# Performance work log

Hardware: AMD Instinct MI355X
Metric: run time of the kernel (lower is better)

Reference implementation:

```python
"""One inference step of a hybrid diffusion / flow-matching backbone (DEPTH layers).

Each layer: adaLN-modulated sandwich-RMSNorm token-mixer sub-layer with two parallel
branches on the same normalised input, (A) an order-2 Hyena long convolution with
two-sided implicit filters and (B) bidirectional multi-scale retention in chunkwise
recurrent form, merged by per-channel sigmoid gates and one output projection;
then an adaLN-modulated sandwich-RMSNorm ConvFFN (gated MLP with a centred width-3
depthwise conv between up-projection and activation).

Group (i): context tokens x_prompt (BATCH, SEQ, D_MODEL), modulated by c_ctx (D_MODEL,),
read only context tokens. Group (ii): latent tokens x_sample (DEC_BATCH, DEC_SEQ, D_MODEL),
modulated by c (DEC_BATCH, D_MODEL); their retention scans (one per direction) start from
the cached final context-scan states state_ret.

Inputs (cache): state_ret (DEC_BATCH, DEPTH, 2, N_RET_HEADS, RET_HEAD_DIM, RET_HEAD_DIM)
  axis 2 = direction (0 forward, 1 backward); matrix = sum_m gamma^(dist) k_m v_m^T.
Returns tuple:
  y_prompt      (BATCH, SEQ, D_MODEL)
  y_sample      (DEC_BATCH, DEC_SEQ, D_MODEL)
  new_state_ret (BATCH, DEPTH, 2, N_RET_HEADS, RET_HEAD_DIM, RET_HEAD_DIM)
"""
import math
import jax
import jax.numpy as jnp
from jax import lax

D_MODEL = 2048
BATCH = 32
SEQ = 256
DEPTH = 1
DEC_BATCH = 2
DEC_SEQ = 1024

GRID_W = 64
D_HY = 1024
HY_ORDER = 2
HY_BANDS = 16
HY_EMB = 1 + 2 * HY_BANDS
HY_FILTER_HIDDEN = 64
HY_DECAY_FAST = 0.3
HY_DECAY_SLOW = 1.5
HY_DECAY_TARGET = 1e-2
N_RET_HEADS = 8
RET_HEAD_DIM = 128
D_RET = N_RET_HEADS * RET_HEAD_DIM
RET_CHUNK = 128
ROPE_BASE = 10000.0
ROPE_FREQS = RET_HEAD_DIM // 4
D_FF = 5632
N_IN = 3 * D_HY + 4 * D_RET + 2 * D_MODEL
RMS_EPS = 1e-6
GN_EPS = 1e-5
FILTER_EPS = 1e-6
F32 = jnp.float32


def rmsnorm(x, g):
    xf = x.astype(F32)
    y = xf * lax.rsqrt(jnp.mean(xf * xf, axis=-1, keepdims=True) + RMS_EPS)
    return (y * g.astype(F32)).astype(x.dtype)


def dwconv3(x, w):
    xp = jnp.pad(x, ((0, 0), (1, 1), (0, 0)))
    return xp[:, :-2] * w[0] + xp[:, 1:-1] * w[1] + xp[:, 2:] * w[2]


def rope_2d(L):
    ROWS = L // GRID_W
    row = jnp.repeat(jnp.arange(ROWS), GRID_W).astype(F32)
    col = jnp.tile(jnp.arange(GRID_W), ROWS).astype(F32)
    inv = ROPE_BASE ** (-jnp.arange(ROPE_FREQS, dtype=F32) / ROPE_FREQS)
    ang = jnp.concatenate([row[:, None] * inv, col[:, None] * inv], axis=-1)
    return jnp.cos(ang), jnp.sin(ang)


def apply_rope(x, cos, sin):
    half = x.shape[-1] // 2
    x1, x2 = x[..., :half], x[..., half:]
    c = cos[None, :, None, :]
    s = sin[None, :, None, :]
    return jnp.concatenate([x1 * c - x2 * s, x2 * c + x1 * s], axis=-1)


def hyena_filter_fft(L, w1, b1, w2, b2, w3, b3, freq, decay):
    n = jnp.arange(L, dtype=F32)
    t = n / L
    f = jnp.linspace(1e-4, HY_BANDS - 1, HY_BANDS, dtype=F32)
    w = 2.0 * math.pi * n / L
    z = jnp.concatenate([t[:, None], jnp.cos(w[:, None] * f), jnp.sin(w[:, None] * f)], axis=-1)
    fr = freq.astype(F32)
    h = jnp.sin(fr[0] * (z @ w1.astype(F32) + b1.astype(F32)))
    h = jnp.sin(fr[1] * (h @ w2.astype(F32) + b2.astype(F32)))
    h = (h @ w3.astype(F32) + b3.astype(F32)).reshape(L, 2, HY_ORDER, D_HY)
    h = h * jnp.exp(-t[:, None, None, None] * jnp.abs(decay.astype(F32))[None])
    h_fwd, h_bwd = h[:, 0], h[:, 1]
    k = jnp.concatenate([h_fwd, jnp.zeros((1, HY_ORDER, D_HY), F32), h_bwd[1:][::-1]], axis=0)
    k = k / (jnp.sum(jnp.abs(k), axis=0, keepdims=True) + FILTER_EPS)
    return jnp.fft.rfft(k, axis=0)


def fftconv(u, kf, bias):
    L = u.shape[1]
    uf = jnp.fft.rfft(u, n=2 * L, axis=1)
    y = jnp.fft.irfft(uf * kf[None], n=2 * L, axis=1)[:, :L]
    return y + u * bias


def ret_chunk_scan(q, k, v, gamma, state0):
    B, L, H, _ = q.shape
    DV = v.shape[-1]
    C = RET_CHUNK
    N = L // C
    log_g = jnp.log(gamma)
    idx = jnp.arange(C, dtype=F32)
    diff = idx[:, None] - idx[None, :]
    intra = jnp.where(diff[None] >= 0, jnp.exp(log_g[:, None, None] * jnp.maximum(diff, 0.0)[None]), 0.0)
    xi = jnp.exp(log_g[None, :] * (idx[:, None] + 1.0))
    zeta = jnp.exp(log_g[None, :] * (C - 1.0 - idx)[:, None])
    chunk_decay = jnp.exp(log_g * C)

    def chunks(a):
        return a.reshape(B, N, C, H, a.shape[-1]).transpose(1, 0, 2, 3, 4)

    def step(R, qkv):
        qc, kc, vc = qkv
        s = jnp.einsum('bihd,bjhd->bhij', qc, kc) * intra[None]
        o = jnp.einsum('bhij,bjhe->bihe', s, vc) + jnp.einsum('bihd,bhde->bihe', qc, R) * xi[None, :, :, None]
        R = R * chunk_decay[None, :, None, None] + jnp.einsum('bjhd,bjhe->bhde', kc * zeta[None, :, :, None], vc)
        return R, o

    R, o = lax.scan(step, state0, (chunks(q), chunks(k), chunks(v)))
    return o.transpose(1, 0, 2, 3, 4).reshape(B, L, H, DV), R


def token_mixer(h, rope, state0, w_in, hy_short_w, hy_w1, hy_b1, hy_w2, hy_b2, hy_w3, hy_b3,
                hy_freq, hy_decay, hy_bias, ret_decay_logit, ret_gn, w_br_hy, w_br_ret, w_out):
    dt = h.dtype
    B, L, _ = h.shape
    proj = h @ w_in
    o_ret = 3 * D_HY
    o_gate = o_ret + 4 * D_RET
    hy = dwconv3(proj[..., :o_ret], hy_short_w).astype(F32)
    x1, x2, v_h = jnp.split(hy, 3, axis=-1)
    kf = hyena_filter_fft(L, hy_w1, hy_b1, hy_w2, hy_b2, hy_w3, hy_b3, hy_freq, hy_decay)
    hb = hy_bias.astype(F32)
    z = x1 * fftconv(v_h, kf[:, 0], hb[0])
    y_hy = x2 * fftconv(z, kf[:, 1], hb[1])
    q, k, v, g = jnp.split(proj[..., o_ret:o_gate].astype(F32), 4, axis=-1)
    q = q.reshape(B, L, N_RET_HEADS, RET_HEAD_DIM)
    k = k.reshape(B, L, N_RET_HEADS, RET_HEAD_DIM)
    v = v.reshape(B, L, N_RET_HEADS, RET_HEAD_DIM)
    if rope is not None:
        q = apply_rope(q, rope[0], rope[1])
        k = apply_rope(k, rope[0], rope[1])
    k = k * RET_HEAD_DIM ** -0.5
    gamma = jax.nn.sigmoid(ret_decay_logit.astype(F32))
    s0 = state0.astype(F32)
    o_f, r_f = ret_chunk_scan(q, k, v, gamma[0], s0[:, 0])
    o_b, r_b = ret_chunk_scan(q[:, ::-1], k[:, ::-1], v[:, ::-1], gamma[1], s0[:, 1])
    o = o_f + o_b[:, ::-1]
    mu = jnp.mean(o, axis=-1, keepdims=True)
    var = jnp.mean(jnp.square(o - mu), axis=-1, keepdims=True)
    o = ((o - mu) * lax.rsqrt(var + GN_EPS)).reshape(B, L, D_RET) * ret_gn.astype(F32)
    y_ret = o * jax.nn.silu(g)
    g_hy, g_ret = jnp.split(jax.nn.sigmoid(proj[..., o_gate:].astype(F32)), 2, axis=-1)
    merged = (g_hy * (y_hy.astype(dt) @ w_br_hy).astype(F32)
              + g_ret * (y_ret.astype(dt) @ w_br_ret).astype(F32))
    out = merged.astype(dt) @ w_out
    return out.astype(dt), jnp.stack([r_f, r_b], axis=1)


def block(x, mod, rope, state0, norms, mixer_p, ffn_p):
    g_pre_m, g_post_m, g_pre_f, g_post_f = norms
    ffn_w_up, ffn_conv, ffn_w_down = ffn_p
    mod = mod.astype(x.dtype)
    shift_m, scale_m, gate_m, shift_f, scale_f, gate_f = jnp.split(mod, 6, axis=-1)
    h = rmsnorm(x, g_pre_m) * (1.0 + scale_m) + shift_m
    m, st = token_mixer(h, rope, state0, *mixer_p)
    x = x + (gate_m * rmsnorm(m, g_post_m)).astype(x.dtype)
    h = rmsnorm(x, g_pre_f) * (1.0 + scale_f) + shift_f
    u = dwconv3(h @ ffn_w_up, ffn_conv)
    a, b = jnp.split(u, 2, axis=-1)
    f = (jax.nn.gelu(a, approximate=True) * b) @ ffn_w_down
    x = x + (gate_f * rmsnorm(f, g_post_f)).astype(x.dtype)
    return x, st


def setup_inputs(seed: int = 0) -> dict:
    key = jax.random.key(seed)
    ks = jax.random.split(key, 40)

    def nrm(k, shape, scale):
        return jax.random.normal(k, shape, jnp.float32) * scale

    hy_rates = jnp.abs(jnp.linspace(math.log(HY_DECAY_TARGET) / HY_DECAY_FAST,
                                    math.log(HY_DECAY_TARGET) / HY_DECAY_SLOW, D_HY, dtype=jnp.float32))
    gam = 1.0 - 2.0 ** (-5.0 - jnp.arange(N_RET_HEADS, dtype=jnp.float32))
    ret_logit = jnp.log(gam) - jnp.log1p(-gam)
    FH = HY_FILTER_HIDDEN
    return {
        'x_prompt': nrm(ks[0], (BATCH, SEQ, D_MODEL), 1.0),
        'x_sample': nrm(ks[1], (DEC_BATCH, DEC_SEQ, D_MODEL), 1.0),
        'state_ret': nrm(ks[2], (DEC_BATCH, DEPTH, 2, N_RET_HEADS, RET_HEAD_DIM, RET_HEAD_DIM), 0.5),
        'c': nrm(ks[3], (DEC_BATCH, D_MODEL), 1.0),
        'c_ctx': nrm(ks[4], (D_MODEL,), 1.0),
        'w_ada': nrm(ks[5], (DEPTH, D_MODEL, 6 * D_MODEL), 0.5 * D_MODEL ** -0.5),
        'b_ada': nrm(ks[6], (DEPTH, 6 * D_MODEL), 0.02),
        'norm_pre_mix': 1.0 + nrm(ks[7], (DEPTH, D_MODEL), 0.05),
        'norm_post_mix': 1.0 + nrm(ks[8], (DEPTH, D_MODEL), 0.05),
        'norm_pre_ffn': 1.0 + nrm(ks[9], (DEPTH, D_MODEL), 0.05),
        'norm_post_ffn': 1.0 + nrm(ks[10], (DEPTH, D_MODEL), 0.05),
        'w_in': nrm(ks[11], (DEPTH, D_MODEL, N_IN), D_MODEL ** -0.5),
        'hy_short_w': nrm(ks[12], (DEPTH, 3, 3 * D_HY), 3 ** -0.5),
        'hy_w1': nrm(ks[13], (DEPTH, HY_EMB, FH), HY_EMB ** -0.5),
        'hy_b1': nrm(ks[14], (DEPTH, FH), 0.1),
        'hy_w2': nrm(ks[15], (DEPTH, FH, FH), FH ** -0.5),
        'hy_b2': nrm(ks[16], (DEPTH, FH), 0.1),
        'hy_w3': nrm(ks[17], (DEPTH, FH, 2 * HY_ORDER * D_HY), FH ** -0.5),
        'hy_b3': nrm(ks[18], (DEPTH, 2 * HY_ORDER * D_HY), 0.02),
        'hy_freq': 1.0 + nrm(ks[19], (DEPTH, 2, FH), 0.1),
        'hy_decay': hy_rates * (1.0 + nrm(ks[20], (DEPTH, 2, HY_ORDER, D_HY), 0.05)),
        'hy_bias': nrm(ks[21], (DEPTH, HY_ORDER, D_HY), 0.1),
        'ret_decay_logit': ret_logit + nrm(ks[22], (DEPTH, 2, N_RET_HEADS), 0.01),
        'ret_gn': 1.0 + nrm(ks[23], (DEPTH, D_RET), 0.05),
        'w_br_hy': nrm(ks[24], (DEPTH, D_HY, D_MODEL), D_HY ** -0.5),
        'w_br_ret': nrm(ks[25], (DEPTH, D_RET, D_MODEL), D_RET ** -0.5),
        'w_out': nrm(ks[26], (DEPTH, D_MODEL, D_MODEL), D_MODEL ** -0.5),
        'ffn_w_up': nrm(ks[27], (DEPTH, D_MODEL, 2 * D_FF), D_MODEL ** -0.5),
        'ffn_conv': nrm(ks[28], (DEPTH, 3, 2 * D_FF), 3 ** -0.5),
        'ffn_w_down': nrm(ks[29], (DEPTH, D_FF, D_MODEL), D_FF ** -0.5),
    }


def reference(x_prompt, x_sample, state_ret, c, c_ctx, w_ada, b_ada, norm_pre_mix, norm_post_mix,
              norm_pre_ffn, norm_post_ffn, w_in, hy_short_w, hy_w1, hy_b1, hy_w2, hy_b2, hy_w3, hy_b3,
              hy_freq, hy_decay, hy_bias, ret_decay_logit, ret_gn, w_br_hy, w_br_ret, w_out,
              ffn_w_up, ffn_conv, ffn_w_down):
    zero_state = jnp.zeros((x_prompt.shape[0], 2, N_RET_HEADS, RET_HEAD_DIM, RET_HEAD_DIM), F32)
    rope = rope_2d(x_sample.shape[1])
    x_p = x_prompt
    x_s = x_sample
    states = []
    for l in range(DEPTH):
        mixer_p = (w_in[l], hy_short_w[l], hy_w1[l], hy_b1[l], hy_w2[l], hy_b2[l], hy_w3[l], hy_b3[l],
                   hy_freq[l], hy_decay[l], hy_bias[l], ret_decay_logit[l], ret_gn[l],
                   w_br_hy[l], w_br_ret[l], w_out[l])
        norms = (norm_pre_mix[l], norm_post_mix[l], norm_pre_ffn[l], norm_post_ffn[l])
        ffn_p = (ffn_w_up[l], ffn_conv[l], ffn_w_down[l])
        mod_ctx = (jax.nn.silu(c_ctx) @ w_ada[l] + b_ada[l])[None, None, :]
        mod_lat = (jax.nn.silu(c) @ w_ada[l] + b_ada[l])[:, None, :]
        x_p, st = block(x_p, mod_ctx, None, zero_state, norms, mixer_p, ffn_p)
        x_s, _ = block(x_s, mod_lat, rope, state_ret[:, l], norms, mixer_p, ffn_p)
        states.append(st)
    new_state_ret = jnp.stack(states, axis=1)
    return (x_p, x_s, new_state_ret)
```

## Files before the change

### kernel.hip

```cpp
#include <hip/hip_runtime.h>
#include <cstdio>
#include <cstdint>

#ifndef MK_N_LAUNCHES
#define MK_N_LAUNCHES 1
#endif

#define LAS __attribute__((address_space(3)))
#define GAS __attribute__((address_space(1)))
typedef unsigned short bf16_t;
typedef short bf16x8 __attribute__((ext_vector_type(8)));
typedef float f32x4 __attribute__((ext_vector_type(4)));
typedef float f32x2 __attribute__((ext_vector_type(2)));
typedef float f32x16 __attribute__((ext_vector_type(16)));
typedef unsigned u32x4 __attribute__((ext_vector_type(4)));
typedef unsigned u32x2 __attribute__((ext_vector_type(2)));

constexpr int DM = 2048, TP = 8192, TSM = 2048, TT = 10240, LP = 256, LS = 1024;
constexpr int NIN = 11264, DHY = 1024, NH = 8, HD = 128, DFF = 5632;
constexpr int NPJ = 8192;
constexpr int O_Q = 0, O_K = 1024, O_V = 2048, O_G = 3072, O_GHY = 4096, O_GRET = 6144;
constexpr int NWAVES = 8, NTHREADS = 512;

constexpr size_t MiB = 1u << 20;
constexpr size_t WS_CTL = 0, CTL_ZERO_BYTES = 1 * MiB;
constexpr size_t WS_MODP = 1 * MiB;
constexpr size_t WS_MODC = 1 * MiB + 512 * 1024;
constexpr int CW_ADA = 2048;
enum { MC_AM = 0, MC_BM, MC_GM, MC_AF, MC_BF, MC_GF };
constexpr size_t WS_R1 = 6 * MiB;
constexpr size_t WS_R2 = 46 * MiB;
constexpr size_t WS_X1T = 46 * MiB, WS_X2T = 66 * MiB, WS_VT = 276 * MiB;
constexpr size_t WS_WOUT = 86 * MiB, WS_WBRH = 94 * MiB, WS_WBRR = 98 * MiB;
constexpr size_t WS_PROJ = 116 * MiB;
constexpr size_t WS_WUP = 336 * MiB, WS_WDOWN = 380 * MiB, WS_END = 402 * MiB;
constexpr size_t WS_ACT2 = 116 * MiB, WS_FSLAB = 226 * MiB, WS_UE = 292 * MiB;
constexpr size_t OUT_WIN = 0, OUT_F256 = 44 * MiB, OUT_F1024 = 48 * MiB, OUT_STATE = 80 * MiB;
constexpr int CW_BAR = 4096;

typedef __bf16 bf16v2 __attribute__((ext_vector_type(2)));
__device__ __forceinline__ unsigned pk2(float lo, float hi) { const f32x2 v = {lo, hi}; return __builtin_bit_cast(unsigned, __builtin_convertvector(v, bf16v2)); }
__device__ __forceinline__ unsigned f2bf(float f) { return pk2(f, 0.f) & 0xffffu; }
__device__ __forceinline__ float bflo(unsigned w) { return __builtin_bit_cast(float, w << 16); }
__device__ __forceinline__ float bfhi(unsigned w) { return __builtin_bit_cast(float, w & 0xffff0000u); }
__device__ __forceinline__ float bf2f(bf16_t b) { return __builtin_bit_cast(float, ((unsigned)b) << 16); }
__device__ __forceinline__ f32x4 bf4(u32x2 w) { return (f32x4){bflo(w.x), bfhi(w.x), bflo(w.y), bfhi(w.y)}; }
__device__ __forceinline__ float sigmoidf_(float x) { return 1.0f / (1.0f + __expf(-x)); }

namespace pg8 {
constexpr int BM = 256, BK = 64, HALF = 128, HTB = HALF * BK * 2, STAGE_BYTES = 8 * HTB, NXCD = 8, WGM = 8;
__host__ __device__ __forceinline__ int lds_byte(int r, int c) { const int st = (r >> 4) * 2 + (c >> 5), rr = r & 15, cc = c & 31, ob = rr * 64 + cc * 2; return st * 1024 + (ob ^ (((ob >> 9) & 1) << 5)); }
__host__ __device__ __forceinline__ void stage_rc(int b, int& R, int& C) { const int st = b / 1024, sb = b % 1024, swz = sb ^ (((sb >> 9) & 1) << 5); R = (st >> 1) * 16 + swz / 64; C = (st & 1) * 32 + (swz % 64) / 2; }
__host__ __device__ __forceinline__ int perm32(int rho) { const int n = rho >> 4, i = rho & 15; return 8 * (i >> 2) + 4 * n + (i & 3); }

struct Unit { int pm, pn, sub, kt0, nkt, part; };
struct Gemm { const bf16_t* A0; const bf16_t* A1; const bf16_t* B0; const bf16_t* B1; int M, N, K;
    __device__ __forceinline__ const char* a(int s) const { return (const char*)(s ? A1 : A0); } __device__ __forceinline__ const char* b(int s) const { return (const char*)(s ? B1 : B0); } };

struct Order {
    int nM, nN, nwg, G, c, nsub, ktu; int vc2 = -1;
    __device__ __forceinline__ void init(int M, int N, int K, int G_, int c_, int nsub_) { nM = M / BM; nN = N / BM; nwg = nM * nN; G = G_; c = c_; nsub = nsub_; ktu = K / BK; }
    __device__ __forceinline__ bool next(int i, Unit& u) const {
        const int ii = i / nsub; u.sub = i - ii * nsub; u.kt0 = 0; u.nkt = ktu; u.part = 0;
        const long L = (ii == 1 && vc2 >= 0) ? (long)G + vc2 : (long)ii * G + c; if (L >= nwg) return false;
        int wgid = (int)L; { const int q = nwg / NXCD, r = nwg % NXCD, xcd = wgid % NXCD, off = wgid / NXCD; wgid = (xcd < r ? xcd * (q + 1) : r * (q + 1) + (xcd - r) * q) + off; }
        const int nig = WGM * nN, gid = wgid / nig, fm = gid * WGM, gsz = (nM - fm) < WGM ? (nM - fm) : WGM;
        u.pm = fm + ((wgid % nig) % gsz); u.pn = (wgid % nig) / gsz; return true;
    }
};

struct TwoRoundOrder {
    int ktu, vc; bool ok;
    __device__ __forceinline__ void init(int M, int N, int K, int G, int vc_) { ktu = K / BK; vc = vc_; ok = (G == 256 && M == 10240 && N == 2048 && (ktu % 8) == 0); }
    __device__ __forceinline__ bool next(int i, Unit& u) const {
        const int x = vc >> 5, j = vc & 31; u.sub = 0;
        if (i == 0) { u.pm = 8 * (x >> 1) + (j & 7); u.pn = 4 * (x & 1) + (j >> 3); u.kt0 = 0; u.nkt = ktu; u.part = 0; return true; }
        if (i == 1) { const int q = x & 3; u.pm = 32 + (j & 7); u.pn = 4 * (x >> 2) + (j >> 3); u.kt0 = q * (ktu >> 2); u.nkt = ktu >> 2; u.part = q; return true; }
        return false;
    }
};
__device__ __forceinline__ unsigned cvt_pk_bf16(float lo, float hi) { unsigned r; asm volatile("v_cvt_pk_bf16_f32 %0, %1, %2" : "=v"(r) : "v"(lo), "v"(hi)); return r; }

struct EpiF32 {
    static constexpr bool PERM = false, SWAP = false;
    float* C; int ldc; size_t slab;
    __device__ __forceinline__ bool keep(const Unit&) const { return false; }
    __device__ __forceinline__ void operator()(f32x4 (&acc)[2][2][4][2], const Unit& u, int wr, int wc, int fr, int fq) const {
        const int row0 = u.pm * BM + wr * 64 + fr, col0 = u.pn * BM + wc * 32 + 4 * fq;
        float* Cp = u.part == 0 ? C : C + slab + (size_t)(u.part - 1) * 2048 * ldc - (size_t)8192 * ldc;
#pragma unroll
        for (int ai = 0; ai < 2; ++ai)
#pragma unroll
            for (int m = 0; m < 4; ++m) { float* rowp = Cp + (size_t)(row0 + ai * HALF + m * 16) * ldc + col0;
#pragma unroll
                for (int bj = 0; bj < 2; ++bj)
#pragma unroll
                    for (int n = 0; n < 2; ++n) *(f32x4*)(rowp + bj * HALF + n * 16) = acc[ai][bj][m][n]; }
    }
};
struct EpiBf16 {
    static constexpr bool PERM = true, SWAP = false;
    bf16_t* O; int ldc; size_t slab;
    __device__ __forceinline__ bool keep(const Unit&) const { return false; }
    __device__ __forceinline__ void operator()(f32x4 (&acc)[2][2][4][2], const Unit& u, int wr, int wc, int fr, int fq) const {
        const int row0 = u.pm * BM + wr * 64 + fr, col0 = u.pn * BM + wc * 32 + 8 * fq;
        bf16_t* Op = u.part == 0 ? O : O + slab + (size_t)(u.part - 1) * 2048 * ldc - (size_t)8192 * ldc;
#pragma unroll
        for (int ai = 0; ai < 2; ++ai)
#pragma unroll
            for (int m = 0; m < 4; ++m) { bf16_t* rowp = Op + (size_t)(row0 + ai * HALF + m * 16) * ldc + col0;
#pragma unroll
                for (int bj = 0; bj < 2; ++bj) { const f32x4 v0 = acc[ai][bj][m][0], v1 = acc[ai][bj][m][1];
                    u32x4 w; w.x = cvt_pk_bf16(v0[0], v0[1]); w.y = cvt_pk_bf16(v0[2], v0[3]); w.z = cvt_pk_bf16(v1[0], v1[1]); w.w = cvt_pk_bf16(v1[2], v1[3]);
                    *(u32x4*)(rowp + bj * HALF) = w; } }
    }
};
__device__ __forceinline__ float dpp_ror1(float x) { return __builtin_bit_cast(float, __builtin_amdgcn_update_dpp(0, __builtin_bit_cast(int, x), 0x121, 0xF, 0xF, false)); }
__device__ __forceinline__ float dpp_ror15(float x) { return __builtin_bit_cast(float, __builtin_amdgcn_update_dpp(0, __builtin_bit_cast(int, x), 0x12F, 0xF, 0xF, false)); }
__device__ __forceinline__ float gelu_gate(float a, float b) { const float u = 1.5957691216057308f * (a + 0.044715f * a * a * a); return a * __builtin_amdgcn_rcpf(1.0f + __expf(-u)) * b; }
struct EpiGate {
    static constexpr bool PERM = true, SWAP = false;
    bf16_t* ACT; bf16_t* UE; const float* cw;
    __device__ __forceinline__ bool keep(const Unit&) const { return false; }
    __device__ __forceinline__ void operator()(f32x4 (&acc)[2][2][4][2], const Unit& u, int wr, int wc, int fr, int fq) const {
        const int colh = u.pn * HALF + wc * 32 + 8 * fq;
#pragma unroll
        for (int ai = 0; ai < 2; ++ai) { const int strip = 2 * ai + wr;
            if (fr < 2 || fr >= 14) { const int m = fr < 2 ? 0 : 3, w = fr < 2 ? fr : fr - 12;
                bf16_t* ue = UE + ((size_t)((u.pm * 4 + strip) * 4 + w) * 2) * DFF + colh;
#pragma unroll
                for (int bj = 0; bj < 2; ++bj) { const f32x4 v0 = m == 0 ? acc[ai][bj][0][0] : acc[ai][bj][3][0], v1 = m == 0 ? acc[ai][bj][0][1] : acc[ai][bj][3][1];
                    u32x4 q; q.x = cvt_pk_bf16(v0[0], v0[1]); q.y = cvt_pk_bf16(v0[2], v0[3]); q.z = cvt_pk_bf16(v1[0], v1[1]); q.w = cvt_pk_bf16(v1[2], v1[3]); *(u32x4*)(ue + (size_t)bj * DFF) = q; } } }
        unsigned pk[2][4][2];
#pragma unroll
        for (int n = 0; n < 2; ++n) {
            f32x4 wa[3], wb[3];
#pragma unroll
            for (int k = 0; k < 3; ++k) { wa[k] = *(const f32x4*)(cw + k * (2 * DFF) + colh + 4 * n); wb[k] = *(const f32x4*)(cw + k * (2 * DFF) + DFF + colh + 4 * n); }
#pragma unroll
            for (int ai = 0; ai < 2; ++ai) {
                float o[4][4];
#pragma unroll
                for (int j = 0; j < 4; ++j) {
                    float ua[4], ub[4];
#pragma unroll
                    for (int bj = 0; bj < 2; ++bj) {
                        float R[4], L[4];
#pragma unroll
                        for (int m = 0; m < 4; ++m) { R[m] = dpp_ror1(acc[ai][bj][m][n][j]); L[m] = dpp_ror15(acc[ai][bj][m][n][j]); }
#pragma unroll
                        for (int m = 0; m < 4; ++m) { const float up = fr == 0 ? (m > 0 ? R[m > 0 ? m - 1 : 0] : 0.f) : R[m], dn = fr == 15 ? (m < 3 ? L[m < 3 ? m + 1 : 3] : 0.f) : L[m];
                            const float cv = (bj == 0 ? wa[0][j] : wb[0][j]) * up + (bj == 0 ? wa[1][j] : wb[1][j]) * acc[ai][bj][m][n][j] + (bj == 0 ? wa[2][j] : wb[2][j]) * dn;
                            if (bj == 0) ua[m] = cv; else ub[m] = cv; } }
#pragma unroll
                    for (int m = 0; m < 4; ++m) o[m][j] = gelu_gate(ua[m], ub[m]);
                }
#pragma unroll
                for (int m = 0; m < 4; ++m) { pk[ai][m][0] = n == 0 ? cvt_pk_bf16(o[m][0], o[m][1]) : pk[ai][m][0]; pk[ai][m][1] = n == 0 ? cvt_pk_bf16(o[m][2], o[m][3]) : pk[ai][m][1];
                    if (n == 1) { const bool edge = (m == 0 && fr == 0) || (m == 3 && fr == 15);
                        u32x4 q; q.x = pk[ai][m][0]; q.y = pk[ai][m][1]; q.z = cvt_pk_bf16(o[m][0], o[m][1]); q.w = cvt_pk_bf16(o[m][2], o[m][3]);
                        if (!edge) *(u32x4*)(ACT + (size_t)(u.pm * BM + ai * HALF + wr * 64 + m * 16 + fr) * DFF + colh) = q; } }
            }
        }
    }
};
struct EpiHyT {
    static constexpr bool PERM = false, SWAP = true;
    bf16_t* x1t; bf16_t* x2t; bf16_t* vt;
    __device__ __forceinline__ bool keep(const Unit&) const { return false; }
    __device__ __forceinline__ void operator()(f32x4 (&acc)[2][2][4][2], const Unit& u, int wr, int wc, int fr, int fq) const {
        const int ten = u.pn >> 2; bf16_t* pt = ten == 2 ? vt : x1t + (size_t)ten * ((size_t)DHY * TT);
        const int ch0 = (u.pn & 3) * BM + wc * 32 + fr, tok0 = u.pm * BM + wr * 64 + 4 * fq;
#pragma unroll
        for (int bj = 0; bj < 2; ++bj)
#pragma unroll
            for (int n = 0; n < 2; ++n) { bf16_t* cp = pt + (size_t)(ch0 + bj * HALF + n * 16) * TT + tok0;
#pragma unroll
                for (int ai = 0; ai < 2; ++ai)
#pragma unroll
                    for (int m = 0; m < 4; ++m) { const f32x4 v = acc[ai][bj][m][n]; u32x2 w; w.x = cvt_pk_bf16(v[0], v[1]); w.y = cvt_pk_bf16(v[2], v[3]); *(u32x2*)(cp + ai * HALF + m * 16) = w; } }
    }
};
struct EpiMerge {
    static constexpr bool PERM = true, SWAP = false;
    bf16_t* O; const bf16_t* proj;
    __device__ __forceinline__ bool keep(const Unit& u) const { return u.sub == 0; }
    static __device__ __forceinline__ f32x4 rcp4(const f32x4 v) { f32x4 r; r.x = __builtin_amdgcn_rcpf(v.x); r.y = __builtin_amdgcn_rcpf(v.y); r.z = __builtin_amdgcn_rcpf(v.z); r.w = __builtin_amdgcn_rcpf(v.w); return r; }
    static __device__ __forceinline__ f32x4 enlo(const u32x4 g) { f32x4 r; r.x = __expf(-fminf(fmaxf(bflo(g.x), -30.f), 30.f)); r.y = __expf(-fminf(fmaxf(bfhi(g.x), -30.f), 30.f)); r.z = __expf(-fminf(fmaxf(bflo(g.y), -30.f), 30.f)); r.w = __expf(-fminf(fmaxf(bfhi(g.y), -30.f), 30.f)); return r; }
    static __device__ __forceinline__ f32x4 enhi(const u32x4 g) { f32x4 r; r.x = __expf(-fminf(fmaxf(bflo(g.z), -30.f), 30.f)); r.y = __expf(-fminf(fmaxf(bfhi(g.z), -30.f), 30.f)); r.z = __expf(-fminf(fmaxf(bflo(g.w), -30.f), 30.f)); r.w = __expf(-fminf(fmaxf(bfhi(g.w), -30.f), 30.f)); return r; }
    __device__ __forceinline__ void operator()(f32x4 (&acc)[2][2][4][2], const Unit& u, int wr, int wc, int fr, int fq) const {
        const int row0 = u.pm * BM + wr * 64 + fr, col0 = u.pn * BM + wc * 32 + 8 * fq;
        if (u.sub == 0) {
#pragma unroll
            for (int ai = 0; ai < 2; ++ai)
#pragma unroll
                for (int m = 0; m < 4; ++m) { const size_t row = (size_t)(row0 + ai * HALF + m * 16); const bf16_t* prow = proj + row * NPJ + col0;
#pragma unroll
                    for (int bj = 0; bj < 2; ++bj) {
                        const u32x4 gb = *(const u32x4*)(prow + O_GRET + bj * HALF), ga = *(const u32x4*)(prow + O_GHY + bj * HALF);
                        const f32x4 b0 = enlo(gb), b1 = enhi(gb), a0 = enlo(ga), a1 = enhi(ga);
                        acc[ai][bj][m][0] = acc[ai][bj][m][0] * ((1.0f + b0) * rcp4(1.0f + a0));
                        acc[ai][bj][m][1] = acc[ai][bj][m][1] * ((1.0f + b1) * rcp4(1.0f + a1)); } }
        } else {
#pragma unroll
            for (int ai = 0; ai < 2; ++ai)
#pragma unroll
                for (int m = 0; m < 4; ++m) { const size_t row = (size_t)(row0 + ai * HALF + m * 16); const bf16_t* prow = proj + row * NPJ + col0;
#pragma unroll
                    for (int bj = 0; bj < 2; ++bj) {
                        const u32x4 gb = *(const u32x4*)(prow + O_GRET + bj * HALF);
                        const f32x4 b0 = enlo(gb), b1 = enhi(gb);
                        const f32x4 v0 = acc[ai][bj][m][0] * rcp4(1.0f + b0), v1 = acc[ai][bj][m][1] * rcp4(1.0f + b1);
                        u32x4 w; w.x = cvt_pk_bf16(v0[0], v0[1]); w.y = cvt_pk_bf16(v0[2], v0[3]); w.z = cvt_pk_bf16(v1[0], v1[1]); w.w = cvt_pk_bf16(v1[2], v1[3]);
                        *(u32x4*)(O + row * DM + col0 + bj * HALF) = w; } }
        }
    }
};

template <class Epi, class Sched>
__device__ __forceinline__ void gemm_phase(LAS unsigned char* lds, const Gemm g, const Sched& S, const Epi& E) {
    int tid = threadIdx.x; asm volatile("" : "+v"(tid));
    const int wid = __builtin_amdgcn_readfirstlane(tid >> 6), lane = tid & 63, wr = wid >> 2, wc = wid & 3, fr = lane & 15, fq = lane >> 4;
    const int K = g.K;
    unsigned voffA[2], voffB[2];
#pragma unroll
    for (int i = 0; i < 2; ++i) { int R, C; stage_rc(tid * 16 + i * 8192, R, C); const int Rb = Epi::PERM ? ((R & ~31) + perm32(R & 31)) : R;
        voffA[i] = (unsigned)(R * K + C) * 2u; voffB[i] = (unsigned)(Rb * K + C) * 2u; }
    const size_t kstep = (size_t)(BK * 2);
    const size_t hstep = (size_t)HALF * K * 2;
    const size_t tstep = 2 * hstep;
    const unsigned ldsw = (unsigned)wid * 1024u;
    const int aoff = lds_byte(wr * 64 + fr, fq * 8), boff = lds_byte(wc * 32 + fr, fq * 8);
#define PG8_SA(b, h) (((b) * 2 + (h)) * HTB)
#define PG8_SB(b, h) ((4 + (b) * 2 + (h)) * HTB)
#define PG8_STAGE(bufoff, gbase, voff) do { _Pragma("unroll") for (int _i = 0; _i < 2; ++_i) \
        __builtin_amdgcn_global_load_lds((const unsigned*)((const char*)(gbase) + (voff)[_i]), (LAS unsigned*)(lds + (bufoff) + ldsw + _i * 8192), 16, 0, 0); } while (0)
#define PG8_LDA(dst, b, h) do { _Pragma("unroll") for (int m = 0; m < 4; ++m) _Pragma("unroll") for (int k = 0; k < 2; ++k) dst[m][k] = *(const LAS bf16x8*)(lds + PG8_SA(b, h) + aoff + m * 2048 + k * 1024); } while (0)
#define PG8_LDB(dst, b, h) do { _Pragma("unroll") for (int n = 0; n < 2; ++n) _Pragma("unroll") for (int k = 0; k < 2; ++k) dst[n][k] = *(const LAS bf16x8*)(lds + PG8_SB(b, h) + boff + n * 2048 + k * 1024); } while (0)
#define PG8_MMA(ai, bj, At, Bt) do { __builtin_amdgcn_s_setprio(1); _Pragma("unroll") for (int m = 0; m < 4; ++m) _Pragma("unroll") for (int n = 0; n < 2; ++n) _Pragma("unroll") for (int k = 0; k < 2; ++k) \
        acc[ai][bj][m][n] = Epi::SWAP ? __builtin_amdgcn_mfma_f32_16x16x32_bf16(At[m][k], Bt[n][k], acc[ai][bj][m][n], 0, 0, 0) : __builtin_amdgcn_mfma_f32_16x16x32_bf16(Bt[n][k], At[m][k], acc[ai][bj][m][n], 0, 0, 0); __builtin_amdgcn_s_setprio(0); } while (0)
#define PG8_WAIT_V(n) asm volatile("s_waitcnt vmcnt(" #n ")" ::: "memory")
#define PG8_WAIT_L(n) asm volatile("s_waitcnt lgkmcnt(" #n ")" ::: "memory")
#define PG8_BAR __builtin_amdgcn_s_barrier()
#define PG8_SCHED __builtin_amdgcn_sched_barrier(0)
    Unit cur, nxt; int ui = 0;
    if (!S.next(0, cur)) return;
    f32x4 acc[2][2][4][2];
#pragma unroll
    for (int a = 0; a < 2; ++a)
#pragma unroll
        for (int b = 0; b < 2; ++b)
#pragma unroll
            for (int m = 0; m < 4; ++m)
#pragma unroll
                for (int n = 0; n < 2; ++n) acc[a][b][m][n] = (f32x4){0.f, 0.f, 0.f, 0.f};
    bf16x8 At[4][2], B0[2][2], B1[2][2];
    const char* cA = g.a(cur.sub) + (size_t)cur.pm * tstep + (size_t)cur.kt0 * kstep; const char* cB = g.b(cur.sub) + (size_t)cur.pn * tstep + (size_t)cur.kt0 * kstep;
    PG8_STAGE(PG8_SB(0, 0), cB, voffB); PG8_STAGE(PG8_SB(0, 1), cB + hstep, voffB); PG8_STAGE(PG8_SA(0, 0), cA, voffA); PG8_STAGE(PG8_SA(0, 1), cA + hstep, voffA);
    if (wr == 1) PG8_BAR;
    PG8_WAIT_V(2); PG8_BAR;
    PG8_STAGE(PG8_SB(1, 0), cB + kstep, voffB); PG8_STAGE(PG8_SA(1, 0), cA + kstep, voffA); PG8_STAGE(PG8_SB(1, 1), cB + hstep + kstep, voffB);
    PG8_WAIT_V(6); PG8_BAR;
    for (;;) {
        const bool has_next = S.next(ui + 1, nxt);
        const char* nA = has_next ? g.a(nxt.sub) + (size_t)nxt.pm * tstep + (size_t)nxt.kt0 * kstep : cA; const char* nB = has_next ? g.b(nxt.sub) + (size_t)nxt.pn * tstep + (size_t)nxt.kt0 * kstep : cB;
        const int nt = cur.nkt;
        for (int t = 0; t < nt; t += 2) {
            const bool last = (t == nt - 2);
            const char* a1 = cA + (size_t)(t + 1) * kstep;
            const char* a2 = last ? nA : cA + (size_t)(t + 2) * kstep; const char* b2 = last ? nB : cB + (size_t)(t + 2) * kstep;
            const char* a3 = a2 + kstep; const char* b3 = b2 + kstep;
            PG8_LDB(B0, 0, 0); PG8_LDB(B1, 0, 1); PG8_SCHED; PG8_LDA(At, 0, 0); PG8_STAGE(PG8_SA(1, 1), a1 + hstep, voffA);
            PG8_WAIT_V(8); PG8_WAIT_L(0); PG8_BAR; PG8_MMA(0, 0, At, B0); PG8_MMA(0, 1, At, B1); PG8_BAR; PG8_SCHED;
            PG8_LDA(At, 0, 1); PG8_STAGE(PG8_SB(0, 0), b2, voffB); PG8_STAGE(PG8_SB(0, 1), b2 + hstep, voffB); PG8_STAGE(PG8_SA(0, 0), a2, voffA);
            PG8_WAIT_V(8); PG8_WAIT_L(0); PG8_BAR; PG8_MMA(1, 0, At, B0); PG8_MMA(1, 1, At, B1); PG8_BAR; PG8_SCHED;
            PG8_LDB(B0, 1, 0); PG8_LDB(B1, 1, 1); PG8_SCHED; PG8_LDA(At, 1, 0); PG8_STAGE(PG8_SA(0, 1), a2 + hstep, voffA);
            PG8_WAIT_V(8); PG8_WAIT_L(0); PG8_BAR; PG8_MMA(0, 0, At, B0); PG8_MMA(0, 1, At, B1); PG8_BAR; PG8_SCHED;
            PG8_LDA(At, 1, 1); PG8_STAGE(PG8_SB(1, 0), b3, voffB); PG8_STAGE(PG8_SB(1, 1), b3 + hstep, voffB); PG8_STAGE(PG8_SA(1, 0), a3, voffA);
            PG8_WAIT_V(8); PG8_WAIT_L(0); PG8_BAR; PG8_MMA(1, 0, At, B0); PG8_MMA(1, 1, At, B1); PG8_BAR; PG8_SCHED;
        }
        if (wr == 0) PG8_BAR;
        E(acc, cur, wr, wc, fr, fq);
        if (!has_next) break;
        if (!E.keep(cur)) {
#pragma unroll
            for (int a = 0; a < 2; ++a)
#pragma unroll
                for (int b = 0; b < 2; ++b)
#pragma unroll
                    for (int m = 0; m < 4; ++m)
#pragma unroll
                        for (int n = 0; n < 2; ++n) acc[a][b][m][n] = (f32x4){0.f, 0.f, 0.f, 0.f};
        }
        cur = nxt; cA = nA; cB = nB; ++ui;
        if (wr == 1) PG8_BAR;
    }
    PG8_WAIT_V(0);
    PG8_BAR;
#undef PG8_SA
#undef PG8_SB
#undef PG8_STAGE
#undef PG8_LDA
#undef PG8_LDB
#undef PG8_MMA
#undef PG8_WAIT_V
#undef PG8_WAIT_L
#undef PG8_BAR
#undef PG8_SCHED
}
}

#define XB_TMO      128
#define XB_XCNT(j)  (256  + 64 * (j))
#define XB_XSUB(j)  (1280 + 64 * (j))
#define XB_XGEN(j)  (2304 + 64 * (j))
#define XB_TOP      3328
#define XB_TOPGEN   3392
#define XCD_BAR_WORDS 3456
#define XB_SPIN_CAP (1u << 20)
__device__ __forceinline__ unsigned xb_ld(unsigned* p)              { return __hip_atomic_load(p, __ATOMIC_RELAXED, __HIP_MEMORY_SCOPE_AGENT); }
__device__ __forceinline__ unsigned xb_add(unsigned* p, unsigned v) { return __hip_atomic_fetch_add(p, v, __ATOMIC_RELAXED, __HIP_MEMORY_SCOPE_AGENT); }
__device__ __forceinline__ unsigned xb_xcc_id() { return (unsigned)__builtin_amdgcn_s_getreg((3 << 11) | 20) & 0xFu; }
#define XB_SPIN(cond, bar) do { unsigned _sp = 0; while (cond) { __builtin_amdgcn_s_sleep(1); \
    if ((++_sp & 255u) == 0u) { if (xb_ld(&(bar)[XB_TMO])) break; if (_sp > XB_SPIN_CAP) { atomicAdd(&(bar)[XB_TMO], 1u); break; } } } } while (0)
struct XcdBarrier { unsigned* bar; unsigned x; volatile LAS unsigned* st; };
__device__ __forceinline__ XcdBarrier xcd_barrier_post(unsigned* bar, volatile LAS unsigned* st) {
    XcdBarrier b; b.bar = bar; b.x = xb_xcc_id(); b.st = st;
    if (threadIdx.x == 0) (void)xb_add(&bar[XB_XCNT(b.x)], 1u);
    return b;
}
__device__ __forceinline__ void xcd_barrier_complete(unsigned* bar, unsigned x, unsigned& nloc, unsigned& nx) {
    const unsigned G = gridDim.x * gridDim.y * gridDim.z;
    unsigned sum, cnt, mine, sp = 0u;
    for (;;) {
        sum = 0u; cnt = 0u; mine = 0u;
#pragma unroll
        for (unsigned j = 0; j < 16; ++j) { const unsigned c = xb_ld(&bar[XB_XCNT(j)]); sum += c; cnt += (c > 0u) ? 1u : 0u; mine = (j == x) ? c : mine; }
        if (sum == G) break;
        __builtin_amdgcn_s_sleep(1);
        if ((++sp & 255u) == 0u) { if (xb_ld(&bar[XB_TMO])) break; if (sp > XB_SPIN_CAP) { atomicAdd(&bar[XB_TMO], 1u); break; } }
    }
    nloc = mine > 0u ? mine : 1u; nx = cnt > 0u ? cnt : 1u;
}
__device__ __forceinline__ void xcd_barrier(const XcdBarrier& b) {
    asm volatile("s_waitcnt vmcnt(0)" ::: "memory");
    __syncthreads();
    if (threadIdx.x == 0) {
        unsigned* bar = b.bar;
        __builtin_amdgcn_s_waitcnt(0);
        unsigned nloc = b.st[0], nx = b.st[1];
        if (nloc == 0u) { xcd_barrier_complete(bar, b.x, nloc, nx); b.st[0] = nloc; b.st[1] = nx; }
        const unsigned old = xb_add(&bar[XB_XSUB(b.x)], 1u);
        const unsigned gen = old / nloc;
        if (old + 1u == (gen + 1u) * nloc) {
            __builtin_amdgcn_fence(__ATOMIC_RELEASE, "agent");
            asm volatile("s_waitcnt vmcnt(0)" ::: "memory");
            const unsigned og = xb_add(&bar[XB_TOP], 1u);
            const unsigned tg = og / nx;
            if (og + 1u == (tg + 1u) * nx) xb_add(&bar[XB_TOPGEN], 1u);
            else XB_SPIN(xb_ld(&bar[XB_TOPGEN]) == tg, bar);
            __builtin_amdgcn_fence(__ATOMIC_ACQUIRE, "agent");
            xb_add(&bar[XB_XGEN(b.x)], 1u);
            asm volatile("s_waitcnt vmcnt(0)" ::: "memory");
        } else {
            XB_SPIN(xb_ld(&bar[XB_XGEN(b.x)]) == gen, bar);
            __builtin_amdgcn_fence(__ATOMIC_ACQUIRE, "agent");
            asm volatile("s_waitcnt vmcnt(0)" ::: "memory");
        }
    }
    __syncthreads();
}

constexpr int LDS_BYTES = 155648;
constexpr int LDS_MISC = 155648 - 256;
struct Args { const GAS float* in[30]; GAS float* out; GAS unsigned char* ws; int ph_lo, ph_hi, li, pad; };
struct Ctx {
    LAS unsigned char* lds; int tid, lane, wave, vcu, G;
    const GAS float* const* in_; GAS float* out_; GAS unsigned char* ws_;
    __device__ __forceinline__ const float* inp(int i) const { return (const float*)in_[i]; }
    __device__ __forceinline__ unsigned char* wsp() const { return (unsigned char*)ws_; }
    __device__ __forceinline__ float* outp() const { return (float*)out_; }
};
enum { I_XP = 0, I_XS, I_STATE, I_C, I_CCTX, I_WADA, I_BADA, I_NPREM, I_NPOSTM, I_NPREF, I_NPOSTF, I_WIN, I_HYSW, I_HYW1, I_HYB1, I_HYW2, I_HYB2, I_HYW3, I_HYB3,
       I_HYFREQ, I_HYDECAY, I_HYBIAS, I_RETLOGIT, I_RETGN, I_WBRH, I_WBRR, I_WOUT, I_WUP, I_FFNCONV, I_WDOWN };

__device__ __forceinline__ Ctx phase_ctx(const Ctx& F) { Ctx G = F; G.tid = threadIdx.x; G.lane = G.tid & 63; asm volatile("" : "+s"(G.out_), "+s"(G.ws_)); return G; }
__device__ __forceinline__ Ctx fresh(const Ctx& F) { Ctx G = F; G.tid = threadIdx.x; G.lane = G.tid & 63; asm volatile("" : "+v"(G.tid), "+v"(G.lane)); return G; }
__device__ __forceinline__ float wave_sum(float v) {
#pragma unroll
    for (int o = 1; o < 64; o <<= 1) v += __shfl_xor(v, o);
    return v;
}
__device__ __forceinline__ int row_mv(int r) { return r < TP ? 0 : 1 + ((r - TP) >> 10); }
__device__ __forceinline__ const float* x_row(const Ctx& F, int r) { return r < TP ? F.inp(I_XP) + (size_t)r * DM : F.inp(I_XS) + (size_t)(r - TP) * DM; }

template <bool GATEP = false>
__device__ __forceinline__ void transpose_item(const float* W, int K, int N, bf16_t* WT, int item, int lane) {
    const int nblk = N / 64, kb = item / nblk, nb = item % nblk, k0 = 64 * kb, n0 = 64 * nb;
    const int r0 = !GATEP ? n0 : (n0 < DFF ? 256 * (n0 >> 7) + (n0 & 127) : 256 * ((n0 - DFF) >> 7) + 128 + ((n0 - DFF) & 127));
    const float* src = W + (size_t)k0 * N + n0 + lane;
    float v[64];
#pragma unroll
    for (int i = 0; i < 64; ++i) v[i] = src[(size_t)i * N];
    bf16_t* dst = WT + (size_t)(r0 + lane) * K + k0;
#pragma unroll
    for (int j = 0; j < 8; ++j) { u32x4 o; o.x = pk2(v[8 * j], v[8 * j + 1]); o.y = pk2(v[8 * j + 2], v[8 * j + 3]); o.z = pk2(v[8 * j + 4], v[8 * j + 5]); o.w = pk2(v[8 * j + 6], v[8 * j + 7]);
        *(u32x4*)(dst + 8 * j) = o; }
}

__device__ __forceinline__ void ada_item(const Ctx& F0, int it) {
    const Ctx F = fresh(F0);
    const int cs = it >> 1, kh = it & 1, c0 = 96 * cs, k0 = 1024 * kh, tid = F.tid;
    LAS float* sv = (LAS float*)F.lds;
    LAS float* red = sv + 3 * 1024;
    for (int i = tid; i < 1024; i += NTHREADS) {
        const float a = F.inp(I_CCTX)[k0 + i], b = F.inp(I_C)[k0 + i], c = F.inp(I_C)[DM + k0 + i];
        sv[i] = a * sigmoidf_(a); sv[1024 + i] = b * sigmoidf_(b); sv[2048 + i] = c * sigmoidf_(c);
    }
    __syncthreads();
    const int cl = tid % 24, rg = tid / 24;
    if (rg < 21) {
        f32x4 a0 = {0, 0, 0, 0}, a1 = {0, 0, 0, 0}, a2 = {0, 0, 0, 0};
        const float* wp = F.inp(I_WADA) + (size_t)k0 * 12288 + c0 + 4 * cl;
#pragma unroll 7
        for (int r = rg; r < 1024; r += 21) { const f32x4 w = *(const f32x4*)(wp + (size_t)r * 12288); a0 += w * sv[r]; a1 += w * sv[1024 + r]; a2 += w * sv[2048 + r]; }
        *(LAS f32x4*)(red + (rg * 3 + 0) * 96 + 4 * cl) = a0; *(LAS f32x4*)(red + (rg * 3 + 1) * 96 + 4 * cl) = a1; *(LAS f32x4*)(red + (rg * 3 + 2) * 96 + 4 * cl) = a2;
    }
    __syncthreads();
    if (tid < 288) { const int j = tid / 96, c = tid % 96; float s = 0.f;
        for (int g = 0; g < 21; ++g) s += red[(g * 3 + j) * 96 + c];
        __hip_atomic_store((float*)(F.wsp() + WS_MODP) + kh * 3 * 12288 + j * 12288 + c0 + c, s, __ATOMIC_RELAXED, __HIP_MEMORY_SCOPE_AGENT); }
    asm volatile("s_waitcnt vmcnt(0)" ::: "memory");
    __syncthreads();
    if (tid == 0) __hip_atomic_fetch_add((unsigned*)(F.wsp() + WS_CTL) + CW_ADA, 1u, __ATOMIC_RELAXED, __HIP_MEMORY_SCOPE_AGENT);
}

struct W3Frag { f32x4 w[2][8]; };
__device__ __forceinline__ void filt_w3_issue(W3Frag& f, const float* p) {
#pragma unroll
    for (int ks = 0; ks < 2; ++ks)
#pragma unroll
        for (int jj = 0; jj < 8; ++jj) f.w[ks][jj] = *(const f32x4*)(p + (size_t)(32 * ks + jj) * 4096);
}
__device__ __forceinline__ void filt_out(const W3Frag& f, const bf16x8 (&ah)[2], const bf16x8 (&al)[2], const f32x4 b3, const f32x4 dec, float* fo, int L, const float (&tn)[4]) {
#pragma unroll
    for (int e = 0; e < 4; ++e) { f32x4 acc = {0.f, 0.f, 0.f, 0.f};
#pragma unroll
        for (int ks = 0; ks < 2; ++ks) { u32x4 hi, lo;
#pragma unroll
            for (int p = 0; p < 4; ++p) { const float x0 = f.w[ks][2 * p][e], x1 = f.w[ks][2 * p + 1][e]; const unsigned h = pk2(x0, x1); hi[p] = h; lo[p] = pk2(x0 - bflo(h), x1 - bfhi(h)); }
            const bf16x8 bh = __builtin_bit_cast(bf16x8, hi), bl = __builtin_bit_cast(bf16x8, lo);
            acc = __builtin_amdgcn_mfma_f32_16x16x32_bf16(ah[ks], bh, acc, 0, 0, 0);
            acc = __builtin_amdgcn_mfma_f32_16x16x32_bf16(al[ks], bh, acc, 0, 0, 0);
            acc = __builtin_amdgcn_mfma_f32_16x16x32_bf16(ah[ks], bl, acc, 0, 0, 0); }
        f32x4 o;
#pragma unroll
        for (int i = 0; i < 4; ++i) o[i] = (acc[i] + b3[e]) * __expf(-tn[i] * fabsf(dec[e]));
        *(f32x4*)(fo + (size_t)e * L) = o; }
}
__device__ __forceinline__ void filt_item(const Ctx& F0, int v, int ch, int cq) {
    const Ctx F = fresh(F0);
    const int L = v ? LS : LP, t0 = 16 * ch, tid = F.tid, lane = F.lane, wave = F.wave;
    LAS float* zf = (LAS float*)F.lds;
    LAS float* h1 = zf + 16 * 36;
    LAS bf16_t* hh = (LAS bf16_t*)(h1 + 16 * 64);
    LAS float* w1s = h1 + 16 * 64 + 16 * 72;
    LAS float* w2s = w1s + 33 * 64;
    const int tt = tid >> 6, j = tid & 63, n = lane & 15, g = lane >> 4;
    const int col0 = 1024 * cq + 128 * wave + 4 * n;
    const f32x4 w2a = ((const f32x4*)F.inp(I_HYW2))[tid], w2b = ((const f32x4*)F.inp(I_HYW2))[tid + NTHREADS];
    const f32x4 w1a = ((const f32x4*)F.inp(I_HYW1))[tid]; f32x4 w1b = {0.f, 0.f, 0.f, 0.f};
    if (tid < 33 * 16 - NTHREADS) w1b = ((const f32x4*)F.inp(I_HYW1))[tid + NTHREADS];
    const float b1 = F.inp(I_HYB1)[j], fr1 = F.inp(I_HYFREQ)[j], b2 = F.inp(I_HYB2)[j], fr2 = F.inp(I_HYFREQ)[64 + j];
    const f32x4 b3a = *(const f32x4*)(F.inp(I_HYB3) + col0), b3b = *(const f32x4*)(F.inp(I_HYB3) + col0 + 64);
    const f32x4 dca = *(const f32x4*)(F.inp(I_HYDECAY) + col0), dcb = *(const f32x4*)(F.inp(I_HYDECAY) + col0 + 64);
    const float* w3p = F.inp(I_HYW3) + (size_t)(8 * g) * 4096 + col0;
    W3Frag fa; filt_w3_issue(fa, w3p);
    for (int e = tid; e < 16 * 33; e += NTHREADS) { const int te = e / 33, i = e % 33; const float nn = (float)(t0 + te); const float tn = nn / (float)L; const float w = 6.283185307179586f * nn / (float)L;
        float z;
        if (i == 0) z = tn; else { const int fi = (i - 1) & 15; const float f = 1e-4f + (float)fi * ((15.0f - 1e-4f) / 15.0f); z = (i <= 16) ? __cosf(w * f) : __sinf(w * f); }
        zf[te * 36 + i] = z; }
    *(LAS f32x4*)(w2s + 4 * tid) = w2a; *(LAS f32x4*)(w2s + 4 * (tid + NTHREADS)) = w2b;
    *(LAS f32x4*)(w1s + 4 * tid) = w1a; if (tid < 33 * 16 - NTHREADS) *(LAS f32x4*)(w1s + 4 * (tid + NTHREADS)) = w1b;
    __syncthreads();
    { float a0 = b1, a1 = b1;
#pragma unroll
      for (int i = 0; i < 33; ++i) { const float w = w1s[i * 64 + j]; a0 += zf[tt * 36 + i] * w; a1 += zf[(tt + 8) * 36 + i] * w; }
      h1[tt * 64 + j] = __sinf(fr1 * a0); h1[(tt + 8) * 64 + j] = __sinf(fr1 * a1); }
    W3Frag fb; filt_w3_issue(fb, w3p + 64);
    __syncthreads();
    { float a0 = b2, a1 = b2;
#pragma unroll
      for (int i = 0; i < 64; i += 4) { const f32x4 x = *(const LAS f32x4*)(h1 + tt * 64 + i), y = *(const LAS f32x4*)(h1 + (tt + 8) * 64 + i);
#pragma unroll
          for (int k = 0; k < 4; ++k) { const float w = w2s[(i + k) * 64 + j]; a0 += x[k] * w; a1 += y[k] * w; } }
      const float s0 = __sinf(fr2 * a0), s1 = __sinf(fr2 * a1);
      const unsigned hp = pk2(s0, s1); const unsigned lp = pk2(s0 - bflo(hp), s1 - bfhi(hp));
      hh[tt * 72 + j] = (bf16_t)(hp & 0xffffu); hh[(tt + 8) * 72 + j] = (bf16_t)(hp >> 16);
      hh[16 * 72 + tt * 72 + j] = (bf16_t)(lp & 0xffffu); hh[16 * 72 + (tt + 8) * 72 + j] = (bf16_t)(lp >> 16); }
    __syncthreads();
    { bf16x8 ah[2], al[2];
#pragma unroll
      for (int ks = 0; ks < 2; ++ks) { ah[ks] = *(const LAS bf16x8*)(hh + n * 72 + 32 * ks + 8 * g); al[ks] = *(const LAS bf16x8*)(hh + 16 * 72 + n * 72 + 32 * ks + 8 * g); }
      float tn[4];
#pragma unroll
      for (int i = 0; i < 4; ++i) tn[i] = (float)(t0 + 4 * g + i) / (float)L;
      float* fo = (float*)((unsigned char*)F.outp() + (v ? OUT_F1024 : OUT_F256)) + (size_t)col0 * L + t0 + 4 * g;
      filt_out(fa, ah, al, b3a, dca, fo, L, tn);
      filt_out(fb, ah, al, b3b, dcb, fo + (size_t)64 * L, L, tn); }
    __syncthreads();
}

__device__ __forceinline__ void phase_A(const Ctx& F) {
    if ((blockIdx.x & 1) == 0) { for (int it = F.vcu; it < 256; it += F.G) ada_item(F, it); }
    for (int it = F.vcu; it < 320; it += F.G) { const int ch = it >> 2, cq = it & 3; filt_item(F, ch >= 16, ch < 16 ? ch : ch - 16, cq); }
    if ((blockIdx.x & 1) != 0) { for (int it = F.vcu; it < 256; it += F.G) ada_item(F, it); }
    const int gw = F.vcu * NWAVES + F.wave, NGW = F.G * NWAVES;
    constexpr int I_IN = (DM / 64) * (NIN / 64), I_OUT = (DM / 64) * (DM / 64), I_BR = (DHY / 64) * (DM / 64);
    constexpr int NITEMS = I_IN + I_OUT + 2 * I_BR;
#pragma unroll 1
    for (int it = gw; it < NITEMS; it += NGW) {
        int r = it;
        if (r < I_IN) { transpose_item(F.inp(I_WIN), DM, NIN, (bf16_t*)((unsigned char*)F.outp() + OUT_WIN), r, F.lane); continue; } r -= I_IN;
        if (r < I_OUT) { transpose_item(F.inp(I_WOUT), DM, DM, (bf16_t*)(F.wsp() + WS_WOUT), r, F.lane); continue; } r -= I_OUT;
        if (r < I_BR) { transpose_item(F.inp(I_WBRH), DHY, DM, (bf16_t*)(F.wsp() + WS_WBRH), r, F.lane); continue; } r -= I_BR;
        transpose_item(F.inp(I_WBRR), DHY, DM, (bf16_t*)(F.wsp() + WS_WBRR), r, F.lane);
    }
    {
        if (F.tid == 0) { unsigned* cw_ = (unsigned*)(F.wsp() + WS_CTL) + CW_ADA; unsigned sp = 0;
            while (__hip_atomic_load(cw_, __ATOMIC_RELAXED, __HIP_MEMORY_SCOPE_AGENT) < 256u && ++sp < (1u << 22)) __builtin_amdgcn_s_sleep(2);
            __builtin_amdgcn_fence(__ATOMIC_ACQUIRE, "agent"); asm volatile("s_waitcnt vmcnt(0)" ::: "memory"); }
        __syncthreads();
        float* mc = (float*)(F.wsp() + WS_MODC);
        for (int e = F.vcu * NTHREADS + F.tid; e < 3 * 6 * DM; e += F.G * NTHREADS) { const int mv = e / (6 * DM), kind = (e / DM) % 6, c = e % DM; float v;
            const float* mp = (const float*)(F.wsp() + WS_MODP); const float* ba = F.inp(I_BADA);
            auto mod = [&](int idx) { return __hip_atomic_load(mp + mv * 12288 + idx, __ATOMIC_RELAXED, __HIP_MEMORY_SCOPE_AGENT) + __hip_atomic_load(mp + 3 * 12288 + mv * 12288 + idx, __ATOMIC_RELAXED, __HIP_MEMORY_SCOPE_AGENT) + ba[idx]; };
            if (kind == MC_AM) v = F.inp(I_NPREM)[c] * (1.0f + mod(DM + c)); else if (kind == MC_BM) v = mod(c); else if (kind == MC_GM) v = mod(2 * DM + c) * F.inp(I_NPOSTM)[c];
            else if (kind == MC_AF) v = F.inp(I_NPREF)[c] * (1.0f + mod(4 * DM + c)); else if (kind == MC_BF) v = mod(3 * DM + c); else v = mod(5 * DM + c) * F.inp(I_NPOSTF)[c];
            mc[e] = v; }
    }
}
__device__ __forceinline__ void late_transposes(const Ctx& F, int bi, int nb) {
    const int gw = bi * NWAVES + F.wave, NGW = nb * NWAVES;
    constexpr int I_UP = (DM / 64) * (NIN / 64), I_DN = (DFF / 64) * (DM / 64);
#pragma unroll 1
    for (int it = gw; it < I_UP + I_DN; it += NGW) {
        if (it < I_UP) transpose_item<true>(F.inp(I_WUP), DM, NIN, (bf16_t*)(F.wsp() + WS_WUP), it, F.lane);
        else transpose_item(F.inp(I_WDOWN), DFF, DM, (bf16_t*)(F.wsp() + WS_WDOWN), it - I_UP, F.lane);
    }
}

__device__ __forceinline__ void phase_B(const Ctx& F) {
    LAS float* Am = (LAS float*)F.lds;
    LAS float* Bm = Am + 3 * DM;
    { const float* mc = (const float*)(F.wsp() + WS_MODC);
      for (int i = F.tid; i < 3 * DM; i += NTHREADS) { const int mv = i >> 11, c = i & 2047; Am[i] = mc[(mv * 6 + MC_AM) * DM + c]; Bm[i] = mc[(mv * 6 + MC_BM) * DM + c]; } }
    __syncthreads();
    const int gw = F.vcu * NWAVES + F.wave, NGW = F.G * NWAVES;
    bf16_t* H = (bf16_t*)(F.wsp() + WS_R1);
    for (int r = gw; r < TT; r += NGW) {
        const int mv = row_mv(r); const f32x4* xr = (const f32x4*)x_row(F, r) + F.lane;
        f32x4 v[8]; float ss = 0.f;
#pragma unroll
        for (int j = 0; j < 8; ++j) { v[j] = xr[64 * j]; ss += (v[j].x * v[j].x + v[j].y * v[j].y) + (v[j].z * v[j].z + v[j].w * v[j].w); }
        const float rstd = rsqrtf(wave_sum(ss) * (1.0f / DM) + 1e-6f);
        u32x2* o = (u32x2*)(H + (size_t)r * DM) + F.lane;
#pragma unroll
        for (int j = 0; j < 8; ++j) { const int c = 4 * F.lane + 256 * j; const f32x4 a = *(const LAS f32x4*)(Am + mv * DM + c), b = *(const LAS f32x4*)(Bm + mv * DM + c);
            const f32x4 h = v[j] * rstd * a + b; u32x2 w; w.x = pk2(h.x, h.y); w.y = pk2(h.z, h.w); o[64 * j] = w; }
    }
    __syncthreads();
}

__device__ __forceinline__ void unpack8(const u32x4 a, float (&x)[8]) { x[0] = bflo(a.x); x[1] = bfhi(a.x); x[2] = bflo(a.y); x[3] = bfhi(a.y); x[4] = bflo(a.z); x[5] = bfhi(a.z); x[6] = bflo(a.w); x[7] = bfhi(a.w); }
constexpr int RT_BYTES = 128 * 256;
__device__ __forceinline__ unsigned off_b(unsigned row, unsigned ch) { return 256u * row + 16u * (ch ^ (((row & 3u) << 2) | ((row >> 2) & 3u))); }
__device__ __forceinline__ bf16x8 frag_row(const LAS unsigned char* tile, int rowbase, int lane, int s) { return *(const LAS bf16x8*)(tile + off_b((unsigned)(rowbase + (lane & 31)), (unsigned)(2 * s + (lane >> 5)))); }
typedef short s16x4 __attribute__((ext_vector_type(4)));
template <bool PERM>
__device__ __forceinline__ bf16x8 frag_tr(const LAS unsigned char* tile, int r0, int c, int lane) {
    const unsigned h = lane >> 5, blk = (lane >> 4) & 1, q = (lane & 15) >> 2, p = lane & 3;
    s16x4 v[2];
#pragma unroll
    for (int tp = 0; tp < 2; ++tp) { const unsigned row = (unsigned)r0 + (PERM ? 8u * tp + 4u * h : 8u * h + 4u * tp) + q;
        v[tp] = __builtin_amdgcn_ds_read_tr16_b64_v4i16((LAS s16x4*)(tile + off_b(row, 4u * c + 2u * blk + (p >> 1)) + 8u * (p & 1))); }
    bf16x8 r; r[0] = v[0][0]; r[1] = v[0][1]; r[2] = v[0][2]; r[3] = v[0][3]; r[4] = v[1][0]; r[5] = v[1][1]; r[6] = v[1][2]; r[7] = v[1][3]; return r;
}
struct RowPref { u32x4 lo[2], hi[2]; };
__device__ __forceinline__ void rows_issue(RowPref& p, const bf16_t* src, int tid) {
#pragma unroll
    for (int k = 0; k < 2; ++k) { const int task = tid + NTHREADS * k, r = task >> 3, ch = task & 7; p.lo[k] = *(const u32x4*)(src + (size_t)r * NPJ + 8 * ch); p.hi[k] = *(const u32x4*)(src + (size_t)r * NPJ + 64 + 8 * ch); }
}
template <class RW>
__device__ __forceinline__ void rows_store(const RowPref& p, LAS unsigned char* tile, int tid, bool rope, int t0, float scale, const float (&inv8)[8], RW rw) {
#pragma unroll
    for (int k = 0; k < 2; ++k) { const int task = tid + NTHREADS * k, r = task >> 3, ch = task & 7; const float sc = scale * rw(r);
        float x1[8], x2[8], o1[8], o2[8]; unpack8(p.lo[k], x1); unpack8(p.hi[k], x2);
        if (rope) { const int t = t0 + r; const float pos = (float)(ch < 4 ? (t >> 6) : (t & 63));
#pragma unroll
            for (int j = 0; j < 8; ++j) { const float rev = pos * inv8[j]; const float c = __builtin_amdgcn_cosf(rev) * sc, sn = __builtin_amdgcn_sinf(rev) * sc; o1[j] = x1[j] * c - x2[j] * sn; o2[j] = x2[j] * c + x1[j] * sn; }
        } else {
#pragma unroll
            for (int j = 0; j < 8; ++j) { o1[j] = x1[j] * sc; o2[j] = x2[j] * sc; }
        }
        u32x4 w1, w2; w1.x = pk2(o1[0], o1[1]); w1.y = pk2(o1[2], o1[3]); w1.z = pk2(o1[4], o1[5]); w1.w = pk2(o1[6], o1[7]);
        w2.x = pk2(o2[0], o2[1]); w2.y = pk2(o2[2], o2[3]); w2.z = pk2(o2[4], o2[5]); w2.w = pk2(o2[6], o2[7]);
        *(LAS u32x4*)(tile + off_b(r, ch)) = w1; *(LAS u32x4*)(tile + off_b(r, ch + 8)) = w2; }
}
struct One { __device__ __forceinline__ float operator()(int) const { return 1.0f; } };

struct RetPref { RowPref q, k, v; };
__device__ __forceinline__ void ret_issue(RetPref& p, const Ctx& F, int bg, int h, int qt) {
    const bool smp = bg >= 32; const int rowb = smp ? TP + (bg - 32) * LS : bg * LP; const bf16_t* proj = (const bf16_t*)(F.wsp() + WS_PROJ);
    rows_issue(p.q, proj + (size_t)(rowb + qt * 128) * NPJ + O_Q + h * HD, F.tid); rows_issue(p.k, proj + (size_t)rowb * NPJ + O_K + h * HD, F.tid); rows_issue(p.v, proj + (size_t)rowb * NPJ + O_V + h * HD, F.tid);
}
__device__ __forceinline__ void ret_item(const Ctx& F0, RetPref& pf, int bg, int h, int qt, bool has_next, int nbg, int nh, int nqt) {
    const Ctx F = fresh(F0);
    const bool smp = bg >= 32; const int L = smp ? LS : LP; const int rowb = smp ? TP + (bg - 32) * LS : bg * LP;
    const bf16_t* proj = (const bf16_t*)(F.wsp() + WS_PROJ);
    LAS unsigned char* Qs = F.lds; LAS unsigned char* Ks = Qs + RT_BYTES; LAS unsigned char* Vs = Ks + RT_BYTES;
    const int wm = F.wave >> 1, wn = F.wave & 1, tid = F.tid; int lane = F.lane;
    const float gf = sigmoidf_(F.inp(I_RETLOGIT)[h]), gb = sigmoidf_(F.inp(I_RETLOGIT)[NH + h]); const float lgf = __log2f(gf), lgb = __log2f(gb);
    const float kscale = 0.08838834764831845f;
    float inv8[8];
#pragma unroll
    for (int j = 0; j < 8; ++j) inv8[j] = exp2f(-(float)((8 * (tid & 7) + j) & 31) * 0.41524101186092029f) * 0.15915494309189535f;
    const bf16_t* kbase = proj + (size_t)rowb * NPJ + O_K + h * HD; const bf16_t* vbase = proj + (size_t)rowb * NPJ + O_V + h * HD;
    RowPref& kp = pf.k; RowPref& vp = pf.v;
    rows_store(pf.q, Qs, tid, smp, qt * 128, 1.0f, inv8, One());
    f32x16 oacc[4];
#pragma unroll
    for (int c = 0; c < 4; ++c) oacc[c] = (f32x16){};
    const int nkb = L / 128;
#pragma unroll 1
    for (int kb = 0; kb < nkb; ++kb) {
        rows_store(kp, Ks, tid, smp, kb * 128, kscale, inv8, One());
        rows_store(vp, Vs, tid, false, 0, 1.0f, inv8, One());
        __syncthreads();
        if (kb + 1 < nkb) { rows_issue(kp, kbase + (size_t)(kb + 1) * 128 * NPJ, tid); rows_issue(vp, vbase + (size_t)(kb + 1) * 128 * NPJ, tid); }
        asm volatile("" : "+v"(lane));
#pragma unroll
        for (int st = 0; st < 2; ++st) {
            const int s0 = 64 * wn + 32 * st;
            f32x16 x = (f32x16){};
#pragma unroll
            for (int k = 0; k < 8; ++k) x = __builtin_amdgcn_mfma_f32_32x32x16_bf16(frag_row(Ks, s0, lane, k), frag_row(Qs, 32 * wm, lane, k), x, 0, 0, 0);
            const int d0 = (qt * 128 + 32 * wm + (lane & 31)) - (kb * 128 + s0 + 4 * (lane >> 5));
            unsigned pk[8];
#pragma unroll
            for (int i = 0; i < 16; i += 2) { float v[2];
#pragma unroll
                for (int e = 0; e < 2; ++e) { const int diff = d0 - (((i + e) & 3) + 8 * ((i + e) >> 2));
                    const float d = diff > 0 ? __builtin_amdgcn_exp2f(lgf * (float)diff) : (diff < 0 ? __builtin_amdgcn_exp2f(lgb * (float)(-diff)) : 2.0f); v[e] = x[i + e] * d; }
                pk[i >> 1] = pk2(v[0], v[1]); }
#pragma unroll
            for (int ks2 = 0; ks2 < 2; ++ks2) {
                bf16x8 a; { u32x4 w; w.x = pk[4 * ks2]; w.y = pk[4 * ks2 + 1]; w.z = pk[4 * ks2 + 2]; w.w = pk[4 * ks2 + 3]; a = __builtin_bit_cast(bf16x8, w); }
#pragma unroll
                for (int c = 0; c < 4; ++c) oacc[c] = __builtin_amdgcn_mfma_f32_32x32x16_bf16(a, frag_tr<true>(Vs, s0 + 16 * ks2, c, lane), oacc[c], 0, 0, 0);
            }
        }
        __syncthreads();
    }
    if (smp) {
#pragma unroll 1
        for (int dir = 0; dir < 2; ++dir) {
            const float* st = F.inp(I_STATE) + ((size_t)((bg - 32) * 2 + dir) * NH + h) * HD * HD;
#pragma unroll
            for (int k = 0; k < 4; ++k) { const int e = tid + NTHREADS * k, r = e >> 4, ch = e & 15;
                const f32x4 a = *(const f32x4*)(st + r * HD + 8 * ch), b = *(const f32x4*)(st + r * HD + 8 * ch + 4);
                u32x4 w; w.x = pk2(a.x, a.y); w.y = pk2(a.z, a.w); w.z = pk2(b.x, b.y); w.w = pk2(b.z, b.w); *(LAS u32x4*)(Vs + off_b(r, ch)) = w;
                const int t = qt * 128 + r; const float sc = dir == 0 ? exp2f(lgf * (float)(t + 1)) : exp2f(lgb * (float)(L - t));
                const u32x4 q = *(const LAS u32x4*)(Qs + off_b(r, ch)); u32x4 z;
                z.x = pk2(bflo(q.x) * sc, bfhi(q.x) * sc); z.y = pk2(bflo(q.y) * sc, bfhi(q.y) * sc); z.z = pk2(bflo(q.z) * sc, bfhi(q.z) * sc); z.w = pk2(bflo(q.w) * sc, bfhi(q.w) * sc);
                *(LAS u32x4*)(Ks + off_b(r, ch)) = z; }
            __syncthreads();
#pragma unroll
            for (int ks = 0; ks < 4; ++ks) { const int kk = 4 * wn + ks; const bf16x8 a = frag_row(Ks, 32 * wm, lane, kk);
#pragma unroll
                for (int c = 0; c < 4; ++c) oacc[c] = __builtin_amdgcn_mfma_f32_32x32x16_bf16(a, frag_tr<false>(Vs, 16 * kk, c, lane), oacc[c], 0, 0, 0); }
            __syncthreads();
        }
    }
    { const int r = tid >> 2, qd = tid & 3;
      const size_t row = (size_t)(rowb + qt * 128 + r); const bf16_t* gp = proj + row * NPJ + O_G + h * HD + 32 * qd; const float* gnp = F.inp(I_RETGN) + h * HD + 32 * qd;
      u32x4 gq[4]; f32x4 gn[8];
#pragma unroll
      for (int j = 0; j < 4; ++j) gq[j] = *(const u32x4*)(gp + 8 * j);
#pragma unroll
      for (int j = 0; j < 8; ++j) gn[j] = *(const f32x4*)(gnp + 4 * j);
      if (has_next) ret_issue(pf, F, nbg, nh, nqt);
      LAS float* Os = (LAS float*)F.lds + wn * (128 * 132);
      { LAS float* op = Os + (32 * wm + 4 * (lane >> 5)) * 132 + (lane & 31);
#pragma unroll
        for (int c = 0; c < 4; ++c)
#pragma unroll
            for (int i = 0; i < 16; ++i) op[((i & 3) + 8 * (i >> 2)) * 132 + 32 * c] = oacc[c][i]; }
      __syncthreads();
      const LAS float* o0 = (const LAS float*)F.lds + r * 132 + 32 * qd; float v[32]; float s = 0.f;
#pragma unroll
      for (int j = 0; j < 8; ++j) { const f32x4 x = *(const LAS f32x4*)(o0 + 4 * j) + *(const LAS f32x4*)(o0 + 128 * 132 + 4 * j); v[4 * j] = x.x; v[4 * j + 1] = x.y; v[4 * j + 2] = x.z; v[4 * j + 3] = x.w; s += (x.x + x.y) + (x.z + x.w); }
      s += __shfl_xor(s, 1); s += __shfl_xor(s, 2); const float mu = s * (1.0f / 128.0f); float q = 0.f;
#pragma unroll
      for (int j = 0; j < 32; ++j) { v[j] -= mu; q += v[j] * v[j]; }
      q += __shfl_xor(q, 1); q += __shfl_xor(q, 2); const float rstd = rsqrtf(q * (1.0f / 128.0f) + 1e-5f);
      bf16_t* yo = (bf16_t*)(F.wsp() + WS_R1) + (size_t)TT * DHY + row * DHY + h * HD + 32 * qd;
#pragma unroll
      for (int j = 0; j < 4; ++j) { float gg[8]; unpack8(gq[j], gg); const float gw[8] = {gn[2 * j].x, gn[2 * j].y, gn[2 * j].z, gn[2 * j].w, gn[2 * j + 1].x, gn[2 * j + 1].y, gn[2 * j + 1].z, gn[2 * j + 1].w}; float o[8];
#pragma unroll
          for (int e = 0; e < 8; ++e) { const float gv = gg[e]; o[e] = v[8 * j + e] * rstd * gw[e] * (gv * __builtin_amdgcn_rcpf(1.0f + __expf(-gv))); }
          u32x4 w; w.x = pk2(o[0], o[1]); w.y = pk2(o[2], o[3]); w.z = pk2(o[4], o[5]); w.w = pk2(o[6], o[7]); *(u32x4*)(yo + 8 * j) = w; } }
    __syncthreads();
}
__device__ __forceinline__ void state_item(const Ctx& F0, int b, int h) {
    const Ctx F = fresh(F0);
    const bf16_t* proj = (const bf16_t*)(F.wsp() + WS_PROJ); const int rowb = b * LP;
    LAS unsigned char* Kf = F.lds; LAS unsigned char* Kb = Kf + RT_BYTES; LAS unsigned char* Vs = Kb + RT_BYTES;
    const int wm = F.wave >> 1, wn = F.wave & 1, lane = F.lane, tid = F.tid;
    const float gf = sigmoidf_(F.inp(I_RETLOGIT)[h]), gb = sigmoidf_(F.inp(I_RETLOGIT)[NH + h]); const float lgf = __log2f(gf), lgb = __log2f(gb);
    const float kscale = 0.08838834764831845f;
    float inv8[8];
#pragma unroll
    for (int j = 0; j < 8; ++j) inv8[j] = 0.f;
    f32x16 af[2], ab[2]; af[0] = (f32x16){}; af[1] = (f32x16){}; ab[0] = (f32x16){}; ab[1] = (f32x16){};
    const bf16_t* kbase = proj + (size_t)rowb * NPJ + O_K + h * HD; const bf16_t* vbase = proj + (size_t)rowb * NPJ + O_V + h * HD;
    RowPref kp, vp; rows_issue(kp, kbase, tid); rows_issue(vp, vbase, tid);
#pragma unroll 1
    for (int kb = 0; kb < LP / 128; ++kb) {
        rows_store(kp, Kf, tid, false, 0, kscale, inv8, [=](int r) { return exp2f(lgf * (float)(LP - 1 - (kb * 128 + r))); });
        rows_store(kp, Kb, tid, false, 0, kscale, inv8, [=](int r) { return exp2f(lgb * (float)(kb * 128 + r)); });
        rows_store(vp, Vs, tid, false, 0, 1.0f, inv8, One());
        __syncthreads();
        if (kb + 1 < LP / 128) { rows_issue(kp, kbase + (size_t)(kb + 1) * 128 * NPJ, tid); rows_issue(vp, vbase + (size_t)(kb + 1) * 128 * NPJ, tid); }
#pragma unroll 2
        for (int ks = 0; ks < 8; ++ks) {
            const bf16x8 a_f = frag_tr<false>(Kf, 16 * ks, wm, lane), a_b = frag_tr<false>(Kb, 16 * ks, wm, lane);
#pragma unroll
            for (int nt = 0; nt < 2; ++nt) { const bf16x8 bv = frag_tr<false>(Vs, 16 * ks, 2 * wn + nt, lane);
                af[nt] = __builtin_amdgcn_mfma_f32_32x32x16_bf16(a_f, bv, af[nt], 0, 0, 0); ab[nt] = __builtin_amdgcn_mfma_f32_32x32x16_bf16(a_b, bv, ab[nt], 0, 0, 0); }
        }
        __syncthreads();
    }
    float* so = (float*)((unsigned char*)F.outp() + OUT_STATE) + ((size_t)(b * 2 + 0) * NH + h) * HD * HD;
    float* sb = (float*)((unsigned char*)F.outp() + OUT_STATE) + ((size_t)(b * 2 + 1) * NH + h) * HD * HD;
    { const int o0 = (32 * wm + 4 * (lane >> 5)) * HD + 64 * wn + (lane & 31);
#pragma unroll
      for (int nt = 0; nt < 2; ++nt)
#pragma unroll
        for (int i = 0; i < 16; ++i) { so[o0 + ((i & 3) + 8 * (i >> 2)) * HD + 32 * nt] = af[nt][i]; sb[o0 + ((i & 3) + 8 * (i >> 2)) * HD + 32 * nt] = ab[nt][i]; } }
}

template <bool SMP> struct HyCfg {
    static constexpr int L = SMP ? LS : LP, CP = SMP ? 4160 : 1088  , PU = SMP ? 144 : 272  , NROW = SMP ? 17 : 32,
                         NCHK = SMP ? 16 : 32  , NTAP = 2 * L + 16, NK = (NTAP + NTHREADS - 1) / NTHREADS;
    static constexpr int OFF_U = 16 * CP, BUF = NROW * PU * 2, OFF_RED = OFF_U + 3 * BUF;
};
template <bool SMP>
__device__ __forceinline__ void hy_conv(f32x4 (&acc)[2][2], const LAS unsigned char* ft, const LAS bf16_t* Ub, int wave, int lane) {
    typedef HyCfg<SMP> C;
    const int row = lane & 15, g = lane >> 4;
    const LAS unsigned char* abase = ft + 16 + (7 - (row & 7)) * C::CP + (C::L - 8 - 8 * (row >> 3) + 8 * g) * 2;
    if constexpr (!SMP) {
#pragma unroll 2
        for (int ks = 0; ks < 8; ++ks) {
            bf16x8 b[2];
#pragma unroll
            for (int cg = 0; cg < 2; ++cg) b[cg] = *(const LAS bf16x8*)(Ub + (16 * cg + row) * C::PU + 32 * ks + 8 * g);
#pragma unroll
            for (int mi = 0; mi < 2; ++mi) { const int mt = 2 * wave + mi; const bf16x8 a = *(const LAS bf16x8*)(abase + (32 * ks - 16 * mt) * 2);
#pragma unroll
                for (int cg = 0; cg < 2; ++cg) acc[mi][cg] = __builtin_amdgcn_mfma_f32_16x16x32_bf16(a, b[cg], acc[mi][cg], 0, 0, 0); }
        }
    } else {
        const int mt = wave;
#pragma unroll 1
        for (int d = -7; d <= 7; ++d) {
            const int j = (row & 7) - d; const int brow = (j >= 0 && j < 8) ? (row & 8) + j : 16;
            const LAS bf16_t* bp = Ub + brow * C::PU + 8 * g; const LAS unsigned char* ap = abase + (-16 * mt - 128 * d) * 2;
#pragma unroll
            for (int ks = 0; ks < 4; ++ks) { const bf16x8 a = *(const LAS bf16x8*)(ap + 64 * ks); const bf16x8 b = *(const LAS bf16x8*)(bp + 32 * ks);
                acc[0][0] = __builtin_amdgcn_mfma_f32_16x16x32_bf16(a, b, acc[0][0], 0, 0, 0); }
        }
    }
}
template <bool SMP> struct HyPref {
    static constexpr int NCH = (SMP ? 16 : 32) * HyCfg<SMP>::NCHK, NIT = (NCH + NTHREADS - 1) / NTHREADS;
    float tv[2][HyCfg<SMP>::NK]; u32x4 raw[3][NIT]; unsigned hl[3][NIT], hr[3][NIT]; float sw[3][3], bias[2];
};
template <bool SMP>
__device__ __forceinline__ void hy_issue(HyPref<SMP>& p, const Ctx& F, int c) {
    typedef HyCfg<SMP> C; constexpr int L = C::L; const int tid = F.tid, lane = F.lane;
    const float* ftab = (const float*)((const unsigned char*)F.outp() + (SMP ? OUT_F1024 : OUT_F256));
#pragma unroll
    for (int ten = 0; ten < 3; ++ten)
#pragma unroll
        for (int k = 0; k < 3; ++k) p.sw[ten][k] = F.inp(I_HYSW)[k * 3072 + ten * 1024 + c];
#pragma unroll
    for (int o = 0; o < 2; ++o) { const float* fwd = ftab + (size_t)(o * 1024 + c) * L; const float* bwd = ftab + (size_t)(2048 + o * 1024 + c) * L;
        p.bias[o] = F.inp(I_HYBIAS)[o * 1024 + c];
#pragma unroll
        for (int k = 0; k < C::NK; ++k) { const int i = tid + NTHREADS * k;
            const int ia = i <= L - 1 ? L - 1 - i : (i <= 2 * L - 2 ? i - L + 1 : 0); const float* src = i <= L - 1 ? fwd : bwd;
            const float v = src[ia]; p.tv[o][k] = i <= 2 * L - 2 ? v : 0.f; } }
#pragma unroll
    for (int ten = 0; ten < 3; ++ten) {
        const bf16_t* pt = (const bf16_t*)(F.wsp() + (ten == 0 ? WS_X1T : (ten == 1 ? WS_X2T : WS_VT))) + (size_t)c * TT;
#pragma unroll
        for (int it = 0; it < HyPref<SMP>::NIT; ++it) { const int id = tid + NTHREADS * it; const int r = (id / C::NCHK) % (SMP ? 16 : 32), ci = id % C::NCHK;
            const int tseq = SMP ? (r & 7) * 128 + 8 * ci : 8 * ci;
            const size_t tok = SMP ? (size_t)TP + (size_t)(r >> 3) * LS + tseq : (size_t)r * LP + tseq;
            const bf16_t* src = pt + tok;
            p.raw[ten][it] = *(const u32x4*)src;
            p.hl[ten][it] = (unsigned)src[tseq > 0 ? -1 : 0]; p.hr[ten][it] = (unsigned)src[tseq + 8 < L ? 8 : 7]; } }
}
template <bool SMP>
__device__ __forceinline__ void hy_build(const HyPref<SMP>& p, const Ctx& F, int c) {
    typedef HyCfg<SMP> C; constexpr int L = C::L; const int tid = F.tid, lane = F.lane, wave = F.wave;
    LAS unsigned char* ft = F.lds;
    LAS bf16_t* Vb = (LAS bf16_t*)(F.lds + C::OFF_U); LAS bf16_t* X1 = Vb + C::NROW * C::PU; LAS bf16_t* X2 = X1 + C::NROW * C::PU;
    LAS float* red = (LAS float*)(F.lds + C::OFF_RED);
#pragma unroll
    for (int o = 0; o < 2; ++o) { float s = 0.f;
#pragma unroll
        for (int k = 0; k < C::NK; ++k) s += fabsf(p.tv[o][k]);
        s = wave_sum(s); if (lane == 0) red[o * 8 + wave] = s; }
#pragma unroll
    for (int ten = 0; ten < 3; ++ten) {
        const float w0 = p.sw[ten][0], w1 = p.sw[ten][1], w2 = p.sw[ten][2];
        LAS bf16_t* dst = ten == 0 ? X1 : (ten == 1 ? X2 : Vb);
#pragma unroll
        for (int it = 0; it < HyPref<SMP>::NIT; ++it) { const int id = tid + NTHREADS * it; const int r = (id / C::NCHK) % (SMP ? 16 : 32), ci = id % C::NCHK;
            const int tseq = SMP ? (r & 7) * 128 + 8 * ci : 8 * ci;
            float xc[8]; unpack8(p.raw[ten][it], xc);
            float xl = __shfl_up(xc[7], 1), xr = __shfl_down(xc[0], 1);
            if (lane == 0) xl = bf2f((bf16_t)p.hl[ten][it]); if (lane == 63) xr = bf2f((bf16_t)p.hr[ten][it]);
            if (tseq == 0) xl = 0.f; if (tseq + 8 >= L) xr = 0.f;
            float o[8];
            o[0] = w0 * xl + w1 * xc[0] + w2 * xc[1];
#pragma unroll
            for (int j = 1; j < 7; ++j) o[j] = w0 * xc[j - 1] + w1 * xc[j] + w2 * xc[j + 1];
            o[7] = w0 * xc[6] + w1 * xc[7] + w2 * xr;
            u32x4 w; w.x = pk2(o[0], o[1]); w.y = pk2(o[2], o[3]); w.z = pk2(o[4], o[5]); w.w = pk2(o[6], o[7]);
            if (id < HyPref<SMP>::NCH) *(LAS u32x4*)(dst + r * C::PU + 8 * ci) = w; } }
    if (SMP) { for (int i = tid; i < 2 * C::PU; i += NTHREADS) { if (i < C::PU) Vb[16 * C::PU + i] = 0; else X1[16 * C::PU + i - C::PU] = 0; } }
    __syncthreads();
#pragma unroll
    for (int o = 0; o < 2; ++o) { float tot = 0.f;
#pragma unroll
        for (int w = 0; w < 8; ++w) tot += red[o * 8 + w];
        const float inv = 1.0f / (tot + 1e-6f); const float bias = p.bias[o];
        LAS bf16_t* fo = (LAS bf16_t*)(ft + o * 8 * C::CP) + 8;
#pragma unroll
        for (int k = 0; k < C::NK; ++k) { const int i = tid + NTHREADS * k;
            if (i < C::NTAP) { const bf16_t w = (bf16_t)f2bf(p.tv[o][k] * inv + (i == L - 1 ? bias : 0.f));
#pragma unroll
                for (int m = 0; m < 8; ++m) fo[m * (C::CP / 2) + i - m] = w; } } }
    __syncthreads();
}
template <bool SMP>
__device__ __forceinline__ void hy_compute(const Ctx& F, unsigned long long (&yb)[SMP ? 4 : 16]) {
    typedef HyCfg<SMP> C; const int lane = F.lane, wave = F.wave;
    LAS unsigned char* ft = F.lds;
    LAS bf16_t* Vb = (LAS bf16_t*)(F.lds + C::OFF_U); LAS bf16_t* X1 = Vb + C::NROW * C::PU; LAS bf16_t* X2 = X1 + C::NROW * C::PU;
    const int n = lane & 15, g = lane >> 4;
    constexpr int NMI = SMP ? 1 : 2, NCG = SMP ? 1 : 2;
    { f32x4 acc[2][2]; acc[0][0] = acc[0][1] = acc[1][0] = acc[1][1] = (f32x4){0.f, 0.f, 0.f, 0.f};
      hy_conv<SMP>(acc, ft, Vb, wave, lane);
#pragma unroll
      for (int mi = 0; mi < NMI; ++mi)
#pragma unroll
          for (int cg = 0; cg < NCG; ++cg) { const int mt = SMP ? wave : 2 * wave + mi; LAS bf16_t* p = X1 + (16 * cg + n) * C::PU + 16 * mt + 4 * g;
              const u32x2 xv = *(const LAS u32x2*)p; u32x2 w; w.x = pk2(bflo(xv.x) * acc[mi][cg][0], bfhi(xv.x) * acc[mi][cg][1]); w.y = pk2(bflo(xv.y) * acc[mi][cg][2], bfhi(xv.y) * acc[mi][cg][3]);
              *(LAS u32x2*)p = w; } }
    __syncthreads();
    { f32x4 acc[2][2]; acc[0][0] = acc[0][1] = acc[1][0] = acc[1][1] = (f32x4){0.f, 0.f, 0.f, 0.f};
      hy_conv<SMP>(acc, ft + 8 * C::CP, X1, wave, lane);
#pragma unroll
      for (int mi = 0; mi < NMI; ++mi)
#pragma unroll
          for (int cg = 0; cg < NCG; ++cg) { const int mt = SMP ? wave : 2 * wave + mi; const int tl = 16 * mt + 4 * g;
              const u32x2 xv = *(const LAS u32x2*)(X2 + (16 * cg + n) * C::PU + tl);
              const float y[4] = {bflo(xv.x) * acc[mi][cg][0], bfhi(xv.x) * acc[mi][cg][1], bflo(xv.y) * acc[mi][cg][2], bfhi(xv.y) * acc[mi][cg][3]};
#pragma unroll
              for (int e = 0; e < 4; ++e) { unsigned long long& q = yb[(mi * NCG + cg) * 4 + e]; q = (q >> 16) | ((unsigned long long)f2bf(y[e]) << 48); } } }
    __syncthreads();
}
template <bool SMP>
__device__ __forceinline__ void hy_store(const Ctx& F, const unsigned long long (&yb)[SMP ? 4 : 16], int c0) {
    const int lane = F.lane, wave = F.wave, n = lane & 15, g = lane >> 4;
    constexpr int NMI = SMP ? 1 : 2, NCG = SMP ? 1 : 2;
    bf16_t* Y = (bf16_t*)(F.wsp() + WS_R1);
#pragma unroll
    for (int mi = 0; mi < NMI; ++mi)
#pragma unroll
        for (int cg = 0; cg < NCG; ++cg) { const int mt = SMP ? wave : 2 * wave + mi; const int tl = 16 * mt + 4 * g;
            const size_t tok = SMP ? (size_t)TP + (size_t)(n >> 3) * LS + (n & 7) * 128 + tl : (size_t)(16 * cg + n) * LP + tl;
#pragma unroll
            for (int e = 0; e < 4; ++e) *(unsigned long long*)(Y + (tok + e) * DHY + c0) = yb[(mi * NCG + cg) * 4 + e]; }
}
template <bool SMP>
__device__ __forceinline__ void hyena_items(const Ctx& F0) {
    const Ctx F = fresh(F0);
    HyPref<SMP> p0, p1; unsigned long long yb[SMP ? 4 : 16];
#pragma unroll 1
    for (int c0 = 4 * F.vcu; c0 < DHY; c0 += 4 * F.G) {
        hy_issue<SMP>(p0, F, c0); hy_issue<SMP>(p1, F, c0 + 1);
        hy_build<SMP>(p0, F, c0);     hy_issue<SMP>(p0, F, c0 + 2); hy_compute<SMP>(F, yb);
        hy_build<SMP>(p1, F, c0 + 1); hy_issue<SMP>(p1, F, c0 + 3); hy_compute<SMP>(F, yb);
        hy_build<SMP>(p0, F, c0 + 2); hy_compute<SMP>(F, yb);
        hy_build<SMP>(p1, F, c0 + 3); hy_compute<SMP>(F, yb);
        { const Ctx Fq = fresh(F0); hy_store<SMP>(Fq, yb, c0); }
    }
}

__device__ __forceinline__ void phase_D(const Ctx& F) {
    for (int v = F.vcu; v < 256; v += F.G) {
        RetPref pf;
        if (v < 128) { const int bg = 32 + (v >> 6), h = (v >> 3) & 7, qt = v & 7; ret_issue(pf, F, bg, h, qt); ret_item(F, pf, bg, h, qt, false, 0, 0, 0); }
        else { const int j0 = 4 * (v - 128); ret_issue(pf, F, j0 >> 4, (j0 >> 1) & 7, j0 & 1);
#pragma unroll 1
            for (int k = 0; k < 4; ++k) { const int j = j0 + k, jn = j + 1; ret_item(F, pf, j >> 4, (j >> 1) & 7, j & 1, k < 3, jn >> 4, (jn >> 1) & 7, jn & 1); } }
    }
    for (int j = F.vcu; j < 256; j += F.G) { state_item(F, j >> 3, j & 7); __syncthreads(); }
    hyena_items<true>(F);
    hyena_items<false>(F);
}

__device__ __forceinline__ void phase_G(const Ctx& F) {
    LAS float* Gm = (LAS float*)F.lds; LAS float* Af = Gm + 3 * DM; LAS float* Bf = Af + 3 * DM;
    { const float* mc = (const float*)(F.wsp() + WS_MODC);
      for (int i = F.tid; i < 3 * DM; i += NTHREADS) { const int mv = i >> 11, c = i & 2047; Gm[i] = mc[(mv * 6 + MC_GM) * DM + c]; Af[i] = mc[(mv * 6 + MC_AF) * DM + c]; Bf[i] = mc[(mv * 6 + MC_BF) * DM + c]; } }
    __syncthreads();
    const int gw = F.vcu * NWAVES + F.wave, NGW = F.G * NWAVES;
    const bf16_t* M = (const bf16_t*)(F.wsp() + WS_PROJ); bf16_t* H2 = (bf16_t*)(F.wsp() + WS_R1);
    for (int r = gw; r < TT; r += NGW) {
        const int mv = row_mv(r); const u32x2* mr = (const u32x2*)(M + (size_t)r * DM) + F.lane; const f32x4* xr = (const f32x4*)x_row(F, r) + F.lane;
        f32x4 v[8], xv[8]; float ss = 0.f;
#pragma unroll
        for (int j = 0; j < 8; ++j) xv[j] = xr[64 * j];
        if (r >= TP) { const u32x2* sp = mr + ((size_t)TT * DM - (size_t)TP * DM) / 4;
            u32x2 q0[8], q1[8], q2[8], q3[8];
#pragma unroll
            for (int j = 0; j < 8; ++j) { q0[j] = mr[64 * j]; q1[j] = sp[64 * j]; q2[j] = sp[64 * j + (size_t)TSM * DM / 4]; q3[j] = sp[64 * j + 2 * (size_t)TSM * DM / 4]; }
#pragma unroll
            for (int j = 0; j < 8; ++j) v[j] = (bf4(q0[j]) + bf4(q1[j])) + (bf4(q2[j]) + bf4(q3[j]));
        } else { u32x2 q0[8];
#pragma unroll
            for (int j = 0; j < 8; ++j) q0[j] = mr[64 * j];
#pragma unroll
            for (int j = 0; j < 8; ++j) v[j] = bf4(q0[j]); }
#pragma unroll
        for (int j = 0; j < 8; ++j) ss += (v[j].x * v[j].x + v[j].y * v[j].y) + (v[j].z * v[j].z + v[j].w * v[j].w);
        const float rstd = rsqrtf(wave_sum(ss) * (1.0f / DM) + 1e-6f); float s1 = 0.f;
        f32x4* xo = (f32x4*)(F.outp() + (size_t)r * DM) + F.lane;
#pragma unroll
        for (int j = 0; j < 8; ++j) { const int c = 4 * F.lane + 256 * j; const f32x4 g = *(const LAS f32x4*)(Gm + mv * DM + c);
            const f32x4 x1 = xv[j] + g * (v[j] * rstd); v[j] = x1; s1 += (x1.x * x1.x + x1.y * x1.y) + (x1.z * x1.z + x1.w * x1.w); }
#pragma unroll
        for (int j = 0; j < 8; ++j) xo[64 * j] = v[j];
        const float rstd1 = rsqrtf(wave_sum(s1) * (1.0f / DM) + 1e-6f);
        u32x2* o = (u32x2*)(H2 + (size_t)r * DM) + F.lane;
#pragma unroll
        for (int j = 0; j < 8; ++j) { const int c = 4 * F.lane + 256 * j; const f32x4 a = *(const LAS f32x4*)(Af + mv * DM + c), b = *(const LAS f32x4*)(Bf + mv * DM + c);
            const f32x4 h = v[j] * rstd1 * a + b; u32x2 w; w.x = pk2(h.x, h.y); w.y = pk2(h.z, h.w); o[64 * j] = w; }
    }
    __syncthreads();
}

__device__ __forceinline__ void phase_I(const Ctx& F) {
    const bf16_t* UE = (const bf16_t*)(F.wsp() + WS_UE); bf16_t* ACT = (bf16_t*)(F.wsp() + WS_ACT2); const float* cw = F.inp(I_FFNCONV);
    const int gid = F.vcu * NTHREADS + F.tid, nth = F.G * NTHREADS;
    constexpr int NCG = DFF / 8, NROWS = (TT / 256) * 8, NTASK = NROWS * NCG;
    for (int task = gid; task < NTASK; task += nth) {
        const int ri = task / NCG, cg = task - ri * NCG, c0 = cg * 8;
        const int pm = ri >> 3, strip = (ri >> 1) & 3, e = ri & 1;
        const int r = 64 * strip + (e ? 63 : 0), g = pm * 256 + r;
        const bool smp = g >= TP; const int t = smp ? ((g - TP) & (LS - 1)) : r; const int L = smp ? LS : LP;
        auto ue = [&](int tile, int st, int w, int ab) { return UE + ((size_t)((tile * 4 + st) * 4 + w) * 2 + ab) * DFF + c0; };
        float am[8], ac[8], ap[8], bm[8], bc[8], bp[8];
        unpack8(*(const u32x4*)ue(pm, strip, e ? 3 : 0, 0), ac); unpack8(*(const u32x4*)ue(pm, strip, e ? 3 : 0, 1), bc);
        if (e) { unpack8(*(const u32x4*)ue(pm, strip, 2, 0), am); unpack8(*(const u32x4*)ue(pm, strip, 2, 1), bm); }
        else if (t > 0) { const int tp = strip > 0 ? pm : pm - 1, sp = strip > 0 ? strip - 1 : 3; unpack8(*(const u32x4*)ue(tp, sp, 3, 0), am); unpack8(*(const u32x4*)ue(tp, sp, 3, 1), bm); }
        else {
#pragma unroll
            for (int j = 0; j < 8; ++j) { am[j] = 0.f; bm[j] = 0.f; } }
        if (!e) { unpack8(*(const u32x4*)ue(pm, strip, 1, 0), ap); unpack8(*(const u32x4*)ue(pm, strip, 1, 1), bp); }
        else if (t + 1 < L) { const int tn = strip < 3 ? pm : pm + 1, sn = strip < 3 ? strip + 1 : 0; unpack8(*(const u32x4*)ue(tn, sn, 0, 0), ap); unpack8(*(const u32x4*)ue(tn, sn, 0, 1), bp); }
        else {
#pragma unroll
            for (int j = 0; j < 8; ++j) { ap[j] = 0.f; bp[j] = 0.f; } }
        float wa[3][8], wb[3][8];
#pragma unroll
        for (int k = 0; k < 3; ++k) { const f32x4 a0 = *(const f32x4*)(cw + k * NIN + c0), a1 = *(const f32x4*)(cw + k * NIN + c0 + 4), b0 = *(const f32x4*)(cw + k * NIN + DFF + c0), b1 = *(const f32x4*)(cw + k * NIN + DFF + c0 + 4);
            wa[k][0] = a0.x; wa[k][1] = a0.y; wa[k][2] = a0.z; wa[k][3] = a0.w; wa[k][4] = a1.x; wa[k][5] = a1.y; wa[k][6] = a1.z; wa[k][7] = a1.w;
            wb[k][0] = b0.x; wb[k][1] = b0.y; wb[k][2] = b0.z; wb[k][3] = b0.w; wb[k][4] = b1.x; wb[k][5] = b1.y; wb[k][6] = b1.z; wb[k][7] = b1.w; }
        float o[8];
#pragma unroll
        for (int j = 0; j < 8; ++j) { const float a = wa[0][j] * am[j] + wa[1][j] * ac[j] + wa[2][j] * ap[j]; const float b = wb[0][j] * bm[j] + wb[1][j] * bc[j] + wb[2][j] * bp[j]; o[j] = pg8::gelu_gate(a, b); }
        u32x4 w; w.x = pk2(o[0], o[1]); w.y = pk2(o[2], o[3]); w.z = pk2(o[4], o[5]); w.w = pk2(o[6], o[7]);
        *(u32x4*)(ACT + (size_t)g * DFF + c0) = w;
    }
}

__device__ __forceinline__ void phase_K(const Ctx& F) {
    LAS float* Gf = (LAS float*)F.lds;
    { const float* mc = (const float*)(F.wsp() + WS_MODC);
      for (int i = F.tid; i < 3 * DM; i += NTHREADS) { const int mv = i >> 11, c = i & 2047; Gf[i] = mc[(mv * 6 + MC_GF) * DM + c]; } }
    __syncthreads();
    const int gw = F.vcu * NWAVES + F.wave, NGW = F.G * NWAVES;
    const bf16_t* Fb = (const bf16_t*)(F.wsp() + WS_FSLAB);
    for (int r = gw; r < TT; r += NGW) {
        const int mv = row_mv(r); const u32x2* fr = (const u32x2*)(Fb + (size_t)r * DM) + F.lane;
        f32x4 v[8]; float ss = 0.f;
        if (r >= TP) { const u32x2* sp = fr + ((size_t)TT * DM - (size_t)TP * DM) / 4;
            u32x2 q0[8], q1[8], q2[8], q3[8];
#pragma unroll
            for (int j = 0; j < 8; ++j) { q0[j] = fr[64 * j]; q1[j] = sp[64 * j]; q2[j] = sp[64 * j + (size_t)TSM * DM / 4]; q3[j] = sp[64 * j + 2 * (size_t)TSM * DM / 4]; }
#pragma unroll
            for (int j = 0; j < 8; ++j) v[j] = (bf4(q0[j]) + bf4(q1[j])) + (bf4(q2[j]) + bf4(q3[j]));
        } else { u32x2 q0[8];
#pragma unroll
            for (int j = 0; j < 8; ++j) q0[j] = fr[64 * j];
#pragma unroll
            for (int j = 0; j < 8; ++j) v[j] = bf4(q0[j]); }
#pragma unroll
        for (int j = 0; j < 8; ++j) ss += (v[j].x * v[j].x + v[j].y * v[j].y) + (v[j].z * v[j].z + v[j].w * v[j].w);
        const float rstd = rsqrtf(wave_sum(ss) * (1.0f / DM) + 1e-6f);
        f32x4* xo = (f32x4*)(F.outp() + (size_t)r * DM) + F.lane; f32x4 xv[8];
#pragma unroll
        for (int j = 0; j < 8; ++j) xv[j] = xo[64 * j];
#pragma unroll
        for (int j = 0; j < 8; ++j) { const int c = 4 * F.lane + 256 * j; const f32x4 g = *(const LAS f32x4*)(Gf + mv * DM + c); xv[j] = xv[j] + g * (v[j] * rstd); }
#pragma unroll
        for (int j = 0; j < 8; ++j) xo[64 * j] = xv[j];
    }
}

constexpr int N_PHASES = 11;
template <int LO, int HI>
__global__ void __launch_bounds__(NTHREADS, 2) hyret_fwd(Args args) {
    extern __shared__ __attribute__((aligned(16))) unsigned char lds_raw[];
    Ctx F;
    F.lds = (LAS unsigned char*)lds_raw; F.tid = threadIdx.x; F.lane = F.tid & 63; F.wave = __builtin_amdgcn_readfirstlane(F.tid >> 6);
    F.G = gridDim.x; { const int bx = blockIdx.x; F.vcu = (F.G % 8 == 0) ? (bx % 8) * (F.G / 8) + bx / 8 : bx; }
    F.in_ = args.in; F.out_ = args.out; F.ws_ = args.ws;
    volatile LAS unsigned* MISC = (volatile LAS unsigned*)(F.lds + LDS_MISC);
    if (F.tid < 64) MISC[F.tid] = 0u;
    __syncthreads();
    constexpr int lo = LO, hi = HI;
    XcdBarrier bar; bar.bar = (unsigned*)(F.wsp() + WS_CTL) + CW_BAR + args.li * XCD_BAR_WORDS; bar.x = 0; bar.st = nullptr;
    if constexpr (hi - lo > 1) bar = xcd_barrier_post((unsigned*)(F.wsp() + WS_CTL) + CW_BAR + args.li * XCD_BAR_WORDS, MISC + 8);
#define IN(k) (lo <= (k) && (k) < hi)
#define SEAM(k) do { if constexpr (IN(k) && IN((k) + 1)) xcd_barrier(bar); } while (0)

#define BODY_0  { const Ctx P = phase_ctx(F); phase_A(P); }
#define BODY_1  { const Ctx P = phase_ctx(F); phase_B(P); }
#define BODY_2  { const Ctx P = phase_ctx(F);   \
        { pg8::Gemm g; g.A0 = g.A1 = (const bf16_t*)(P.wsp() + WS_R1); g.B0 = g.B1 = (const bf16_t*)((const unsigned char*)P.outp() + OUT_WIN); g.M = TT; g.N = 3072; g.K = DM; \
          pg8::Order S; S.init(TT, 3072, DM, P.G, (int)blockIdx.x, 1); \
          pg8::EpiHyT E{(bf16_t*)(P.wsp() + WS_X1T), (bf16_t*)(P.wsp() + WS_X2T), (bf16_t*)(P.wsp() + WS_VT)}; \
          pg8::gemm_phase<pg8::EpiHyT, pg8::Order>(P.lds, g, S, E); } \
        { pg8::Gemm g; g.A0 = g.A1 = (const bf16_t*)(P.wsp() + WS_R1); g.B0 = g.B1 = (const bf16_t*)((const unsigned char*)P.outp() + OUT_WIN) + (size_t)3072 * DM; g.M = TT; g.N = NPJ; g.K = DM; \
          pg8::Order S; S.init(TT, NPJ, DM, P.G, (int)blockIdx.x, 1); \
          pg8::EpiBf16 E{(bf16_t*)(P.wsp() + WS_PROJ), NPJ, 0}; \
          pg8::gemm_phase<pg8::EpiBf16, pg8::Order>(P.lds, g, S, E); } }
#define BODY_3  { const Ctx P = phase_ctx(F); phase_D(P); }
#define BODY_4  { const Ctx P = phase_ctx(F);   \
        pg8::Gemm g; g.A0 = (const bf16_t*)(P.wsp() + WS_R1); g.A1 = (const bf16_t*)(P.wsp() + WS_R1) + (size_t)TT * DHY; g.B0 = (const bf16_t*)(P.wsp() + WS_WBRH); g.B1 = (const bf16_t*)(P.wsp() + WS_WBRR); g.M = TT; g.N = DM; g.K = DHY; \
        pg8::Order S; S.init(TT, DM, DHY, P.G, (int)blockIdx.x, 2); S.vc2 = P.vcu; \
        pg8::EpiMerge E{(bf16_t*)(P.wsp() + WS_R2), (const bf16_t*)(P.wsp() + WS_PROJ)}; \
        pg8::gemm_phase<pg8::EpiMerge, pg8::Order>(P.lds, g, S, E); \
        { const int n2 = (TT / 256) * (DM / 256) - P.G;        \
          if (n2 < 0 || n2 >= P.G) late_transposes(P, P.vcu, P.G); else if (P.vcu >= n2) late_transposes(P, P.vcu - n2, P.G - n2); } }
#define BODY_5  { const Ctx P = phase_ctx(F);   \
        pg8::Gemm g; g.A0 = g.A1 = (const bf16_t*)(P.wsp() + WS_R2); g.B0 = g.B1 = (const bf16_t*)(P.wsp() + WS_WOUT); g.M = TT; g.N = DM; g.K = DM; \
        pg8::TwoRoundOrder S; S.init(TT, DM, DM, P.G, P.vcu); \
        pg8::EpiBf16 E{(bf16_t*)(P.wsp() + WS_PROJ), DM, (size_t)TT * DM}; \
        pg8::gemm_phase<pg8::EpiBf16, pg8::TwoRoundOrder>(P.lds, g, S, E); }
#define BODY_6  { const Ctx P = phase_ctx(F); phase_G(P); }
#define BODY_7  { const Ctx P = phase_ctx(F);   \
        pg8::Gemm g; g.A0 = g.A1 = (const bf16_t*)(P.wsp() + WS_R1); g.B0 = g.B1 = (const bf16_t*)(P.wsp() + WS_WUP); g.M = TT; g.N = NIN; g.K = DM; \
        pg8::Order S; S.init(TT, NIN, DM, P.G, (int)blockIdx.x, 1); \
        pg8::EpiGate E{(bf16_t*)(P.wsp() + WS_ACT2), (bf16_t*)(P.wsp() + WS_UE), P.inp(I_FFNCONV)}; \
        pg8::gemm_phase<pg8::EpiGate, pg8::Order>(P.lds, g, S, E); }
#define BODY_8  { const Ctx P = phase_ctx(F); phase_I(P); }
#define BODY_9  { const Ctx P = phase_ctx(F);   \
        pg8::Gemm g; g.A0 = g.A1 = (const bf16_t*)(P.wsp() + WS_ACT2); g.B0 = g.B1 = (const bf16_t*)(P.wsp() + WS_WDOWN); g.M = TT; g.N = DM; g.K = DFF; \
        pg8::TwoRoundOrder S; S.init(TT, DM, DFF, P.G, P.vcu); \
        pg8::EpiBf16 E{(bf16_t*)(P.wsp() + WS_FSLAB), DM, (size_t)TT * DM}; \
        pg8::gemm_phase<pg8::EpiBf16, pg8::TwoRoundOrder>(P.lds, g, S, E); }
#define BODY_10  { const Ctx P = phase_ctx(F); phase_K(P); }
    if constexpr (IN(0)) { BODY_0 } SEAM(0);
    if constexpr (IN(1)) { BODY_1 } SEAM(1);
    if constexpr (IN(2)) { BODY_2 } SEAM(2);
    if constexpr (IN(3)) { BODY_3 } SEAM(3);
    if constexpr (IN(4)) { BODY_4 } SEAM(4);
    if constexpr (IN(5)) { BODY_5 } SEAM(5);
    if constexpr (IN(6)) { BODY_6 } SEAM(6);
    if constexpr (IN(7)) { BODY_7 } SEAM(7);
    if constexpr (IN(8)) { BODY_8 } SEAM(8);
    if constexpr (IN(9)) { BODY_9 } SEAM(9);
    if constexpr (IN(10)) { BODY_10 }
#undef IN
#undef SEAM
}

typedef void (*kern_t)(Args);
template <int PH> static kern_t phase_kernel() { return hyret_fwd<PH, PH + 1>; }
extern "C" void kernel_launch(void* const* d_in, const int* in_sizes, int n_in, void* d_out, int out_size, void* d_ws, size_t ws_size, hipStream_t stream) {
    static int grid = 0;
#if MK_N_LAUNCHES == 1
    static const kern_t kerns[1] = {hyret_fwd<0, N_PHASES>};
    constexpr int NK = 1;
#else
    static const kern_t kerns[N_PHASES] = {phase_kernel<0>(), phase_kernel<1>(), phase_kernel<2>(), phase_kernel<3>(), phase_kernel<4>(), phase_kernel<5>(),
                                           phase_kernel<6>(), phase_kernel<7>(), phase_kernel<8>(), phase_kernel<9>(), phase_kernel<10>()};
    constexpr int NK = N_PHASES;
#endif
    if (grid == 0) {
        if (n_in != 30 || ws_size < WS_END) { fprintf(stderr, "kernel_launch: need 30 inputs and >= %zu bytes of workspace; got n_in %d ws %zu\n", (size_t)WS_END, n_in, ws_size); grid = -1; return; }
        int dev = 0, cus = 0, per_cu = 0;
        if (hipGetDevice(&dev) != hipSuccess || hipDeviceGetAttribute(&cus, hipDeviceAttributeMultiprocessorCount, dev) != hipSuccess) { grid = -1; return; }
        for (int k = 0; k < NK; ++k) {
            if (hipFuncSetAttribute((const void*)kerns[k], hipFuncAttributeMaxDynamicSharedMemorySize, LDS_BYTES) != hipSuccess) { fprintf(stderr, "kernel_launch: hipFuncSetAttribute failed\n"); grid = -1; return; }
            if (hipOccupancyMaxActiveBlocksPerMultiprocessor(&per_cu, (const void*)kerns[k], NTHREADS, LDS_BYTES) != hipSuccess || per_cu < 1) { fprintf(stderr, "kernel_launch: occupancy query says %d blocks per CU for kernel %d\n", per_cu, k); }
        }
        (void)hipGetLastError();
        if (cus != 256) { fprintf(stderr, "kernel_launch: built for a 256-CU device (work decomposition), found %d CUs; nothing launched\n", cus); grid = -1; return; }
        grid = cus;
    }
    if (grid < 0) return;
    (void)hipMemsetAsync((char*)d_ws + WS_CTL, 0, CTL_ZERO_BYTES, stream);
    Args a{};
    for (int i = 0; i < 30; ++i) a.in[i] = (const GAS float*)d_in[i];
    a.out = (GAS float*)d_out; a.ws = (GAS unsigned char*)d_ws;
    for (int k = 0; k < NK; ++k) { a.ph_lo = 0; a.ph_hi = 0; a.li = 0; hipLaunchKernelGGL(kerns[k], dim3(grid), dim3(NTHREADS), LDS_BYTES, stream, a); }
}
```

Measured before the change: 1.532 ms.

## Repack projection gates per thread, permute A rows, and software-pipeline LDS loads

The projection GEMM epilogue now writes the Hyena and retention gate columns into a thread-ordered slab, so the merge GEMM epilogue can read them with contiguous vector loads instead of strided row reads. Unused gate columns shrink the projection pitch. A-row permutations (PERMA) let the gate and Hyena-transpose epilogues write wider 16-byte stores. The change also vectorises the GELU gate with exp2, double-buffers the LDS loads in the Hyena Toeplitz MFMA loops, and stores the intermediate residual as bf16 in workspace rather than fp32 in the output. It also rebalances state items and removes one phase seam. It adds layout complexity, lowers residual precision, and the removed seam risks an ordering hazard.

```diff
diff --git a/kernel.hip b/kernel.hip
--- a/kernel.hip
+++ b/kernel.hip
@@ -18,7 +18,7 @@
 
 constexpr int DM = 2048, TP = 8192, TSM = 2048, TT = 10240, LP = 256, LS = 1024;
 constexpr int NIN = 11264, DHY = 1024, NH = 8, HD = 128, DFF = 5632;
-constexpr int NPJ = 8192;
+constexpr int NPJ = 8192, PJP = 4096;
 constexpr int O_Q = 0, O_K = 1024, O_V = 2048, O_G = 3072, O_GHY = 4096, O_GRET = 6144;
 constexpr int NWAVES = 8, NTHREADS = 512;
 
@@ -26,12 +26,14 @@
 constexpr size_t WS_CTL = 0, CTL_ZERO_BYTES = 1 * MiB;
 constexpr size_t WS_MODP = 1 * MiB;
 constexpr size_t WS_MODC = 1 * MiB + 512 * 1024;
+constexpr int CW_MODC = 2112;
 constexpr int CW_ADA = 2048;
 enum { MC_AM = 0, MC_BM, MC_GM, MC_AF, MC_BF, MC_GF };
 constexpr size_t WS_R1 = 6 * MiB;
 constexpr size_t WS_R2 = 46 * MiB;
 constexpr size_t WS_X1T = 46 * MiB, WS_X2T = 66 * MiB, WS_VT = 276 * MiB;
 constexpr size_t WS_WOUT = 86 * MiB, WS_WBRH = 94 * MiB, WS_WBRR = 98 * MiB;
+constexpr size_t WS_GATE = 196 * MiB;
 constexpr size_t WS_PROJ = 116 * MiB;
 constexpr size_t WS_WUP = 336 * MiB, WS_WDOWN = 380 * MiB, WS_END = 402 * MiB;
 constexpr size_t WS_ACT2 = 116 * MiB, WS_FSLAB = 226 * MiB, WS_UE = 292 * MiB;
@@ -82,7 +84,7 @@
 __device__ __forceinline__ unsigned cvt_pk_bf16(float lo, float hi) { unsigned r; asm volatile("v_cvt_pk_bf16_f32 %0, %1, %2" : "=v"(r) : "v"(lo), "v"(hi)); return r; }
 
 struct EpiF32 {
-    static constexpr bool PERM = false, SWAP = false;
+    static constexpr bool PERM = false, SWAP = false; static constexpr int PERMA = 0;
     float* C; int ldc; size_t slab;
     __device__ __forceinline__ bool keep(const Unit&) const { return false; }
     __device__ __forceinline__ void operator()(f32x4 (&acc)[2][2][4][2], const Unit& u, int wr, int wc, int fr, int fq) const {
@@ -99,7 +101,7 @@
     }
 };
 struct EpiBf16 {
-    static constexpr bool PERM = true, SWAP = false;
+    static constexpr bool PERM = true, SWAP = false; static constexpr int PERMA = 0;
     bf16_t* O; int ldc; size_t slab;
     __device__ __forceinline__ bool keep(const Unit&) const { return false; }
     __device__ __forceinline__ void operator()(f32x4 (&acc)[2][2][4][2], const Unit& u, int wr, int wc, int fr, int fq) const {
@@ -115,22 +117,52 @@
                     *(u32x4*)(rowp + bj * HALF) = w; } }
     }
 };
+struct EpiProj {
+    static constexpr bool PERM = true, SWAP = false; static constexpr int PERMA = 0;
+    bf16_t* O; int ldc; bf16_t* G;
+    __device__ __forceinline__ bool keep(const Unit&) const { return false; }
+    __device__ __forceinline__ void operator()(f32x4 (&acc)[2][2][4][2], const Unit& u, int wr, int wc, int fr, int fq) const {
+        const int row0 = u.pm * BM + wr * 64 + fr, col0 = u.pn * BM + wc * 32 + 8 * fq;
+        const bool gate = u.pn >= O_GHY / BM;
+        const int tid_ = (wr * 4 + wc) * 64 + fq * 16 + fr;
+        bf16_t* gp = G + ((size_t)((u.pn - O_GHY / BM) * (TT / BM) + u.pm) * 16 * NTHREADS + tid_) * 8;
+#pragma unroll
+        for (int ai = 0; ai < 2; ++ai)
+#pragma unroll
+            for (int m = 0; m < 4; ++m) { bf16_t* rowp = O + (size_t)(row0 + ai * HALF + m * 16) * ldc + col0;
+#pragma unroll
+                for (int bj = 0; bj < 2; ++bj) { const f32x4 v0 = acc[ai][bj][m][0], v1 = acc[ai][bj][m][1];
+                    u32x4 w; w.x = cvt_pk_bf16(v0[0], v0[1]); w.y = cvt_pk_bf16(v0[2], v0[3]); w.z = cvt_pk_bf16(v1[0], v1[1]); w.w = cvt_pk_bf16(v1[2], v1[3]);
+                    bf16_t* dst = gate ? gp + (size_t)(((ai * 4 + m) * 2 + bj) * NTHREADS) * 8 : rowp + bj * HALF;
+                    *(u32x4*)dst = w; } }
+    }
+};
 __device__ __forceinline__ float dpp_ror1(float x) { return __builtin_bit_cast(float, __builtin_amdgcn_update_dpp(0, __builtin_bit_cast(int, x), 0x121, 0xF, 0xF, false)); }
 __device__ __forceinline__ float dpp_ror15(float x) { return __builtin_bit_cast(float, __builtin_amdgcn_update_dpp(0, __builtin_bit_cast(int, x), 0x12F, 0xF, 0xF, false)); }
+__device__ __forceinline__ f32x2 gelu_gate2(f32x2 a, f32x2 b) {
+    const f32x2 k1 = {-2.3022082f, -2.3022082f}, k2 = {-0.10294324f, -0.10294324f}, one = {1.0f, 1.0f};
+    const f32x2 p = a * (a * a * k2 + k1);
+    const f32x2 e = {__builtin_amdgcn_exp2f(p[0]), __builtin_amdgcn_exp2f(p[1])};
+    const f32x2 d = e + one;
+    const f32x2 r = {__builtin_amdgcn_rcpf(d[0]), __builtin_amdgcn_rcpf(d[1])};
+    return (a * b) * r;
+}
 __device__ __forceinline__ float gelu_gate(float a, float b) { const float u = 1.5957691216057308f * (a + 0.044715f * a * a * a); return a * __builtin_amdgcn_rcpf(1.0f + __expf(-u)) * b; }
 struct EpiGate {
-    static constexpr bool PERM = true, SWAP = false;
+    static constexpr bool PERM = true, SWAP = false; static constexpr int PERMA = 1;
     bf16_t* ACT; bf16_t* UE; const float* cw;
     __device__ __forceinline__ bool keep(const Unit&) const { return false; }
     __device__ __forceinline__ void operator()(f32x4 (&acc)[2][2][4][2], const Unit& u, int wr, int wc, int fr, int fq) const {
         const int colh = u.pn * HALF + wc * 32 + 8 * fq;
 #pragma unroll
         for (int ai = 0; ai < 2; ++ai) { const int strip = 2 * ai + wr;
-            if (fr < 2 || fr >= 14) { const int m = fr < 2 ? 0 : 3, w = fr < 2 ? fr : fr - 12;
-                bf16_t* ue = UE + ((size_t)((u.pm * 4 + strip) * 4 + w) * 2) * DFF + colh;
-#pragma unroll
-                for (int bj = 0; bj < 2; ++bj) { const f32x4 v0 = m == 0 ? acc[ai][bj][0][0] : acc[ai][bj][3][0], v1 = m == 0 ? acc[ai][bj][0][1] : acc[ai][bj][3][1];
-                    u32x4 q; q.x = cvt_pk_bf16(v0[0], v0[1]); q.y = cvt_pk_bf16(v0[2], v0[3]); q.z = cvt_pk_bf16(v1[0], v1[1]); q.w = cvt_pk_bf16(v1[2], v1[3]); *(u32x4*)(ue + (size_t)bj * DFF) = q; } } }
+            if (fr == 0 || fr == 15) {
+#pragma unroll
+                for (int h = 0; h < 2; ++h) { const int w = fr == 0 ? h : 2 + h;
+                    bf16_t* ue = UE + ((size_t)((u.pm * 4 + strip) * 4 + w) * 2) * DFF + colh;
+#pragma unroll
+                    for (int bj = 0; bj < 2; ++bj) { const f32x4 v0 = fr == 0 ? acc[ai][bj][h][0] : acc[ai][bj][2 + h][0], v1 = fr == 0 ? acc[ai][bj][h][1] : acc[ai][bj][2 + h][1];
+                        u32x4 q; q.x = cvt_pk_bf16(v0[0], v0[1]); q.y = cvt_pk_bf16(v0[2], v0[3]); q.z = cvt_pk_bf16(v1[0], v1[1]); q.w = cvt_pk_bf16(v1[2], v1[3]); *(u32x4*)(ue + (size_t)bj * DFF) = q; } } } }
         unsigned pk[2][4][2];
 #pragma unroll
         for (int n = 0; n < 2; ++n) {
@@ -141,36 +173,37 @@
             for (int ai = 0; ai < 2; ++ai) {
                 float o[4][4];
 #pragma unroll
-                for (int j = 0; j < 4; ++j) {
-                    float ua[4], ub[4];
+                for (int jp = 0; jp < 2; ++jp) {
+                    f32x2 ua[4], ub[4];
 #pragma unroll
                     for (int bj = 0; bj < 2; ++bj) {
-                        float R[4], L[4];
-#pragma unroll
-                        for (int m = 0; m < 4; ++m) { R[m] = dpp_ror1(acc[ai][bj][m][n][j]); L[m] = dpp_ror15(acc[ai][bj][m][n][j]); }
-#pragma unroll
-                        for (int m = 0; m < 4; ++m) { const float up = fr == 0 ? (m > 0 ? R[m > 0 ? m - 1 : 0] : 0.f) : R[m], dn = fr == 15 ? (m < 3 ? L[m < 3 ? m + 1 : 3] : 0.f) : L[m];
-                            const float cv = (bj == 0 ? wa[0][j] : wb[0][j]) * up + (bj == 0 ? wa[1][j] : wb[1][j]) * acc[ai][bj][m][n][j] + (bj == 0 ? wa[2][j] : wb[2][j]) * dn;
-                            if (bj == 0) ua[m] = cv; else ub[m] = cv; } }
-#pragma unroll
-                    for (int m = 0; m < 4; ++m) o[m][j] = gelu_gate(ua[m], ub[m]);
+                        f32x2 x[4];
+#pragma unroll
+                        for (int m = 0; m < 4; ++m) x[m] = (f32x2){acc[ai][bj][m][n][2 * jp], acc[ai][bj][m][n][2 * jp + 1]};
+                        const f32x2 up = {dpp_ror1(x[3][0]), dpp_ror1(x[3][1])}, dn = {dpp_ror15(x[0][0]), dpp_ror15(x[0][1])};
+                        const f32x4 W0 = bj == 0 ? wa[0] : wb[0], W1 = bj == 0 ? wa[1] : wb[1], W2 = bj == 0 ? wa[2] : wb[2];
+                        const f32x2 w0 = {W0[2 * jp], W0[2 * jp + 1]}, w1 = {W1[2 * jp], W1[2 * jp + 1]}, w2 = {W2[2 * jp], W2[2 * jp + 1]};
+                        const f32x2 c0 = w0 * up + w1 * x[0] + w2 * x[1], c1 = w0 * x[0] + w1 * x[1] + w2 * x[2], c2 = w0 * x[1] + w1 * x[2] + w2 * x[3], c3 = w0 * x[2] + w1 * x[3] + w2 * dn;
+                        if (bj == 0) { ua[0] = c0; ua[1] = c1; ua[2] = c2; ua[3] = c3; } else { ub[0] = c0; ub[1] = c1; ub[2] = c2; ub[3] = c3; } }
+#pragma unroll
+                    for (int m = 0; m < 4; ++m) { const f32x2 gg = gelu_gate2(ua[m], ub[m]); o[m][2 * jp] = gg[0]; o[m][2 * jp + 1] = gg[1]; }
                 }
 #pragma unroll
                 for (int m = 0; m < 4; ++m) { pk[ai][m][0] = n == 0 ? cvt_pk_bf16(o[m][0], o[m][1]) : pk[ai][m][0]; pk[ai][m][1] = n == 0 ? cvt_pk_bf16(o[m][2], o[m][3]) : pk[ai][m][1];
                     if (n == 1) { const bool edge = (m == 0 && fr == 0) || (m == 3 && fr == 15);
                         u32x4 q; q.x = pk[ai][m][0]; q.y = pk[ai][m][1]; q.z = cvt_pk_bf16(o[m][0], o[m][1]); q.w = cvt_pk_bf16(o[m][2], o[m][3]);
-                        if (!edge) *(u32x4*)(ACT + (size_t)(u.pm * BM + ai * HALF + wr * 64 + m * 16 + fr) * DFF + colh) = q; } }
+                        if (!edge) *(u32x4*)(ACT + (size_t)(u.pm * BM + ai * HALF + wr * 64 + 4 * fr + m) * DFF + colh) = q; } }
             }
         }
     }
 };
 struct EpiHyT {
-    static constexpr bool PERM = false, SWAP = true;
+    static constexpr bool PERM = false, SWAP = true; static constexpr int PERMA = 2;
     bf16_t* x1t; bf16_t* x2t; bf16_t* vt;
     __device__ __forceinline__ bool keep(const Unit&) const { return false; }
     __device__ __forceinline__ void operator()(f32x4 (&acc)[2][2][4][2], const Unit& u, int wr, int wc, int fr, int fq) const {
         const int ten = u.pn >> 2; bf16_t* pt = ten == 2 ? vt : x1t + (size_t)ten * ((size_t)DHY * TT);
-        const int ch0 = (u.pn & 3) * BM + wc * 32 + fr, tok0 = u.pm * BM + wr * 64 + 4 * fq;
+        const int ch0 = (u.pn & 3) * BM + wc * 32 + fr, tok0 = u.pm * BM + wr * 64 + 8 * fq;
 #pragma unroll
         for (int bj = 0; bj < 2; ++bj)
 #pragma unroll
@@ -178,41 +211,54 @@
 #pragma unroll
                 for (int ai = 0; ai < 2; ++ai)
 #pragma unroll
-                    for (int m = 0; m < 4; ++m) { const f32x4 v = acc[ai][bj][m][n]; u32x2 w; w.x = cvt_pk_bf16(v[0], v[1]); w.y = cvt_pk_bf16(v[2], v[3]); *(u32x2*)(cp + ai * HALF + m * 16) = w; } }
+                    for (int h = 0; h < 2; ++h) { const f32x4 v0 = acc[ai][bj][2 * h][n], v1 = acc[ai][bj][2 * h + 1][n];
+                        u32x4 w; w.x = cvt_pk_bf16(v0[0], v0[1]); w.y = cvt_pk_bf16(v0[2], v0[3]); w.z = cvt_pk_bf16(v1[0], v1[1]); w.w = cvt_pk_bf16(v1[2], v1[3]);
+                        *(u32x4*)(cp + ai * HALF + 32 * h) = w; } }
     }
 };
 struct EpiMerge {
-    static constexpr bool PERM = true, SWAP = false;
-    bf16_t* O; const bf16_t* proj;
+    static constexpr bool PERM = true, SWAP = false; static constexpr int PERMA = 0;
+    bf16_t* O; const bf16_t* gates;
     __device__ __forceinline__ bool keep(const Unit& u) const { return u.sub == 0; }
     static __device__ __forceinline__ f32x4 rcp4(const f32x4 v) { f32x4 r; r.x = __builtin_amdgcn_rcpf(v.x); r.y = __builtin_amdgcn_rcpf(v.y); r.z = __builtin_amdgcn_rcpf(v.z); r.w = __builtin_amdgcn_rcpf(v.w); return r; }
-    static __device__ __forceinline__ f32x4 enlo(const u32x4 g) { f32x4 r; r.x = __expf(-fminf(fmaxf(bflo(g.x), -30.f), 30.f)); r.y = __expf(-fminf(fmaxf(bfhi(g.x), -30.f), 30.f)); r.z = __expf(-fminf(fmaxf(bflo(g.y), -30.f), 30.f)); r.w = __expf(-fminf(fmaxf(bfhi(g.y), -30.f), 30.f)); return r; }
-    static __device__ __forceinline__ f32x4 enhi(const u32x4 g) { f32x4 r; r.x = __expf(-fminf(fmaxf(bflo(g.z), -30.f), 30.f)); r.y = __expf(-fminf(fmaxf(bfhi(g.z), -30.f), 30.f)); r.z = __expf(-fminf(fmaxf(bflo(g.w), -30.f), 30.f)); r.w = __expf(-fminf(fmaxf(bfhi(g.w), -30.f), 30.f)); return r; }
+    template <bool CL> static __device__ __forceinline__ float en1(float x) { if (CL) x = __builtin_amdgcn_fmed3f(x, -30.f, 30.f); return __builtin_amdgcn_exp2f(x * -1.4426950408889634f); }
+    template <bool CL> static __device__ __forceinline__ f32x4 enlo(const u32x4 g) { f32x4 r; r.x = en1<CL>(bflo(g.x)); r.y = en1<CL>(bfhi(g.x)); r.z = en1<CL>(bflo(g.y)); r.w = en1<CL>(bfhi(g.y)); return r; }
+    template <bool CL> static __device__ __forceinline__ f32x4 enhi(const u32x4 g) { f32x4 r; r.x = en1<CL>(bflo(g.z)); r.y = en1<CL>(bfhi(g.z)); r.z = en1<CL>(bflo(g.w)); r.w = en1<CL>(bfhi(g.w)); return r; }
     __device__ __forceinline__ void operator()(f32x4 (&acc)[2][2][4][2], const Unit& u, int wr, int wc, int fr, int fq) const {
         const int row0 = u.pm * BM + wr * 64 + fr, col0 = u.pn * BM + wc * 32 + 8 * fq;
+        const int tid_ = (wr * 4 + wc) * 64 + fq * 16 + fr;
+        const bf16_t* gA = gates + ((size_t)(u.pn * (TT / BM) + u.pm) * 16 * NTHREADS + tid_) * 8; const bf16_t* gB = gA + (size_t)(DM / BM) * (TT / BM) * 16 * NTHREADS * 8;
         if (u.sub == 0) {
 #pragma unroll
             for (int ai = 0; ai < 2; ++ai)
 #pragma unroll
-                for (int m = 0; m < 4; ++m) { const size_t row = (size_t)(row0 + ai * HALF + m * 16); const bf16_t* prow = proj + row * NPJ + col0;
+                for (int mp = 0; mp < 2; ++mp) { u32x4 gb[2][2], ga[2][2];
+#pragma unroll
+                    for (int mm = 0; mm < 2; ++mm)
+#pragma unroll
+                        for (int bj = 0; bj < 2; ++bj) { const size_t ko = (size_t)(((ai * 4 + 2 * mp + mm) * 2 + bj) * NTHREADS) * 8; gb[mm][bj] = *(const u32x4*)(gB + ko); ga[mm][bj] = *(const u32x4*)(gA + ko); }
+#pragma unroll
+                    for (int mm = 0; mm < 2; ++mm)
+#pragma unroll
+                        for (int bj = 0; bj < 2; ++bj) { const int m = 2 * mp + mm;
+                            const f32x4 b0 = enlo<true>(gb[mm][bj]), b1 = enhi<true>(gb[mm][bj]), a0 = enlo<false>(ga[mm][bj]), a1 = enhi<false>(ga[mm][bj]);
+                            acc[ai][bj][m][0] = acc[ai][bj][m][0] * ((1.0f + b0) * rcp4(1.0f + a0));
+                            acc[ai][bj][m][1] = acc[ai][bj][m][1] * ((1.0f + b1) * rcp4(1.0f + a1)); } }
+        } else {
+#pragma unroll
+            for (int ai = 0; ai < 2; ++ai) { u32x4 gb[4][2];
+#pragma unroll
+                for (int m = 0; m < 4; ++m)
+#pragma unroll
+                    for (int bj = 0; bj < 2; ++bj) gb[m][bj] = *(const u32x4*)(gB + (size_t)(((ai * 4 + m) * 2 + bj) * NTHREADS) * 8);
+#pragma unroll
+                for (int m = 0; m < 4; ++m) { const size_t row = (size_t)(row0 + ai * HALF + m * 16);
 #pragma unroll
                     for (int bj = 0; bj < 2; ++bj) {
-                        const u32x4 gb = *(const u32x4*)(prow + O_GRET + bj * HALF), ga = *(const u32x4*)(prow + O_GHY + bj * HALF);
-                        const f32x4 b0 = enlo(gb), b1 = enhi(gb), a0 = enlo(ga), a1 = enhi(ga);
-                        acc[ai][bj][m][0] = acc[ai][bj][m][0] * ((1.0f + b0) * rcp4(1.0f + a0));
-                        acc[ai][bj][m][1] = acc[ai][bj][m][1] * ((1.0f + b1) * rcp4(1.0f + a1)); } }
-        } else {
-#pragma unroll
-            for (int ai = 0; ai < 2; ++ai)
-#pragma unroll
-                for (int m = 0; m < 4; ++m) { const size_t row = (size_t)(row0 + ai * HALF + m * 16); const bf16_t* prow = proj + row * NPJ + col0;
-#pragma unroll
-                    for (int bj = 0; bj < 2; ++bj) {
-                        const u32x4 gb = *(const u32x4*)(prow + O_GRET + bj * HALF);
-                        const f32x4 b0 = enlo(gb), b1 = enhi(gb);
+                        const f32x4 b0 = enlo<true>(gb[m][bj]), b1 = enhi<true>(gb[m][bj]);
                         const f32x4 v0 = acc[ai][bj][m][0] * rcp4(1.0f + b0), v1 = acc[ai][bj][m][1] * rcp4(1.0f + b1);
                         u32x4 w; w.x = cvt_pk_bf16(v0[0], v0[1]); w.y = cvt_pk_bf16(v0[2], v0[3]); w.z = cvt_pk_bf16(v1[0], v1[1]); w.w = cvt_pk_bf16(v1[2], v1[3]);
-                        *(u32x4*)(O + row * DM + col0 + bj * HALF) = w; } }
+                        *(u32x4*)(O + row * DM + col0 + bj * HALF) = w; } } }
         }
     }
 };
@@ -225,7 +271,8 @@
     unsigned voffA[2], voffB[2];
 #pragma unroll
     for (int i = 0; i < 2; ++i) { int R, C; stage_rc(tid * 16 + i * 8192, R, C); const int Rb = Epi::PERM ? ((R & ~31) + perm32(R & 31)) : R;
-        voffA[i] = (unsigned)(R * K + C) * 2u; voffB[i] = (unsigned)(Rb * K + C) * 2u; }
+        const int Ra = Epi::PERMA == 1 ? ((R & ~63) + 4 * (R & 15) + ((R >> 4) & 3)) : Epi::PERMA == 2 ? ((R & ~31) + 8 * ((R >> 2) & 3) + 4 * ((R >> 4) & 1) + (R & 3)) : R;
+        voffA[i] = (unsigned)(Ra * K + C) * 2u; voffB[i] = (unsigned)(Rb * K + C) * 2u; }
     const size_t kstep = (size_t)(BK * 2);
     const size_t hstep = (size_t)HALF * K * 2;
     const size_t tstep = 2 * hstep;
@@ -395,17 +442,21 @@
 __device__ __forceinline__ const float* x_row(const Ctx& F, int r) { return r < TP ? F.inp(I_XP) + (size_t)r * DM : F.inp(I_XS) + (size_t)(r - TP) * DM; }
 
 template <bool GATEP = false>
-__device__ __forceinline__ void transpose_item(const float* W, int K, int N, bf16_t* WT, int item, int lane) {
-    const int nblk = N / 64, kb = item / nblk, nb = item % nblk, k0 = 64 * kb, n0 = 64 * nb;
+__device__ __forceinline__ void transpose_item(const float* W, int K, int N, bf16_t* WT, LAS float* scr, int item, int lane) {
+    const int nblk = N / 32, kb = item / nblk, nb = item % nblk, k0 = 64 * kb, n0 = 32 * nb;
     const int r0 = !GATEP ? n0 : (n0 < DFF ? 256 * (n0 >> 7) + (n0 & 127) : 256 * ((n0 - DFF) >> 7) + 128 + ((n0 - DFF) & 127));
-    const float* src = W + (size_t)k0 * N + n0 + lane;
-    float v[64];
-#pragma unroll
-    for (int i = 0; i < 64; ++i) v[i] = src[(size_t)i * N];
-    bf16_t* dst = WT + (size_t)(r0 + lane) * K + k0;
-#pragma unroll
-    for (int j = 0; j < 8; ++j) { u32x4 o; o.x = pk2(v[8 * j], v[8 * j + 1]); o.y = pk2(v[8 * j + 2], v[8 * j + 3]); o.z = pk2(v[8 * j + 4], v[8 * j + 5]); o.w = pk2(v[8 * j + 6], v[8 * j + 7]);
-        *(u32x4*)(dst + 8 * j) = o; }
+    float v[32];
+#pragma unroll
+    for (int i = 0; i < 32; ++i) v[i] = W[(size_t)(k0 + 2 * i + (lane >> 5)) * N + n0 + (lane & 31)];
+#pragma unroll
+    for (int i = 0; i < 32; ++i) scr[(2 * i + (lane >> 5)) * 33 + (lane & 31)] = v[i];
+    asm volatile("s_waitcnt lgkmcnt(0)" ::: "memory");
+    const int c = lane & 7;
+#pragma unroll
+    for (int j = 0; j < 4; ++j) { const int n = (lane >> 3) + 8 * j; const LAS float* s = scr + (8 * c) * 33 + n;
+        u32x4 o; o.x = pk2(s[0 * 33], s[1 * 33]); o.y = pk2(s[2 * 33], s[3 * 33]); o.z = pk2(s[4 * 33], s[5 * 33]); o.w = pk2(s[6 * 33], s[7 * 33]);
+        *(u32x4*)(WT + (size_t)(r0 + n) * K + k0 + 8 * c) = o; }
+    asm volatile("s_waitcnt lgkmcnt(0)" ::: "memory");
 }
 
 __device__ __forceinline__ void ada_item(const Ctx& F0, int it) {
@@ -515,16 +566,17 @@
     if ((blockIdx.x & 1) == 0) { for (int it = F.vcu; it < 256; it += F.G) ada_item(F, it); }
     for (int it = F.vcu; it < 320; it += F.G) { const int ch = it >> 2, cq = it & 3; filt_item(F, ch >= 16, ch < 16 ? ch : ch - 16, cq); }
     if ((blockIdx.x & 1) != 0) { for (int it = F.vcu; it < 256; it += F.G) ada_item(F, it); }
+    LAS float* scr = (LAS float*)(F.lds + F.wave * 16384);
     const int gw = F.vcu * NWAVES + F.wave, NGW = F.G * NWAVES;
-    constexpr int I_IN = (DM / 64) * (NIN / 64), I_OUT = (DM / 64) * (DM / 64), I_BR = (DHY / 64) * (DM / 64);
+    constexpr int I_IN = (DM / 64) * (NIN / 32), I_OUT = (DM / 64) * (DM / 32), I_BR = (DHY / 64) * (DM / 32);
     constexpr int NITEMS = I_IN + I_OUT + 2 * I_BR;
 #pragma unroll 1
     for (int it = gw; it < NITEMS; it += NGW) {
         int r = it;
-        if (r < I_IN) { transpose_item(F.inp(I_WIN), DM, NIN, (bf16_t*)((unsigned char*)F.outp() + OUT_WIN), r, F.lane); continue; } r -= I_IN;
-        if (r < I_OUT) { transpose_item(F.inp(I_WOUT), DM, DM, (bf16_t*)(F.wsp() + WS_WOUT), r, F.lane); continue; } r -= I_OUT;
-        if (r < I_BR) { transpose_item(F.inp(I_WBRH), DHY, DM, (bf16_t*)(F.wsp() + WS_WBRH), r, F.lane); continue; } r -= I_BR;
-        transpose_item(F.inp(I_WBRR), DHY, DM, (bf16_t*)(F.wsp() + WS_WBRR), r, F.lane);
+        if (r < I_IN) { transpose_item(F.inp(I_WIN), DM, NIN, (bf16_t*)((unsigned char*)F.outp() + OUT_WIN), scr, r, F.lane); continue; } r -= I_IN;
+        if (r < I_OUT) { transpose_item(F.inp(I_WOUT), DM, DM, (bf16_t*)(F.wsp() + WS_WOUT), scr, r, F.lane); continue; } r -= I_OUT;
+        if (r < I_BR) { transpose_item(F.inp(I_WBRH), DHY, DM, (bf16_t*)(F.wsp() + WS_WBRH), scr, r, F.lane); continue; } r -= I_BR;
+        transpose_item(F.inp(I_WBRR), DHY, DM, (bf16_t*)(F.wsp() + WS_WBRR), scr, r, F.lane);
     }
     {
         if (F.tid == 0) { unsigned* cw_ = (unsigned*)(F.wsp() + WS_CTL) + CW_ADA; unsigned sp = 0;
@@ -537,24 +589,32 @@
             auto mod = [&](int idx) { return __hip_atomic_load(mp + mv * 12288 + idx, __ATOMIC_RELAXED, __HIP_MEMORY_SCOPE_AGENT) + __hip_atomic_load(mp + 3 * 12288 + mv * 12288 + idx, __ATOMIC_RELAXED, __HIP_MEMORY_SCOPE_AGENT) + ba[idx]; };
             if (kind == MC_AM) v = F.inp(I_NPREM)[c] * (1.0f + mod(DM + c)); else if (kind == MC_BM) v = mod(c); else if (kind == MC_GM) v = mod(2 * DM + c) * F.inp(I_NPOSTM)[c];
             else if (kind == MC_AF) v = F.inp(I_NPREF)[c] * (1.0f + mod(4 * DM + c)); else if (kind == MC_BF) v = mod(3 * DM + c); else v = mod(5 * DM + c) * F.inp(I_NPOSTF)[c];
-            mc[e] = v; }
+            __hip_atomic_store(mc + e, v, __ATOMIC_RELAXED, __HIP_MEMORY_SCOPE_AGENT); }
+        asm volatile("s_waitcnt vmcnt(0)" ::: "memory");
+        __syncthreads();
+        if (F.tid == 0) __hip_atomic_fetch_add((unsigned*)(F.wsp() + WS_CTL) + CW_MODC, 1u, __ATOMIC_RELAXED, __HIP_MEMORY_SCOPE_AGENT);
     }
 }
 __device__ __forceinline__ void late_transposes(const Ctx& F, int bi, int nb) {
+    LAS float* scr = (LAS float*)(F.lds + F.wave * 16384);
     const int gw = bi * NWAVES + F.wave, NGW = nb * NWAVES;
-    constexpr int I_UP = (DM / 64) * (NIN / 64), I_DN = (DFF / 64) * (DM / 64);
+    constexpr int I_UP = (DM / 64) * (NIN / 32), I_DN = (DFF / 64) * (DM / 32);
 #pragma unroll 1
     for (int it = gw; it < I_UP + I_DN; it += NGW) {
-        if (it < I_UP) transpose_item<true>(F.inp(I_WUP), DM, NIN, (bf16_t*)(F.wsp() + WS_WUP), it, F.lane);
-        else transpose_item(F.inp(I_WDOWN), DFF, DM, (bf16_t*)(F.wsp() + WS_WDOWN), it - I_UP, F.lane);
+        if (it < I_UP) transpose_item<true>(F.inp(I_WUP), DM, NIN, (bf16_t*)(F.wsp() + WS_WUP), scr, it, F.lane);
+        else transpose_item(F.inp(I_WDOWN), DFF, DM, (bf16_t*)(F.wsp() + WS_WDOWN), scr, it - I_UP, F.lane);
     }
 }
 
 __device__ __forceinline__ void phase_B(const Ctx& F) {
     LAS float* Am = (LAS float*)F.lds;
     LAS float* Bm = Am + 3 * DM;
+    if (F.tid == 0) { unsigned* cw_ = (unsigned*)(F.wsp() + WS_CTL) + CW_MODC; unsigned sp = 0;
+        while (__hip_atomic_load(cw_, __ATOMIC_RELAXED, __HIP_MEMORY_SCOPE_AGENT) < (unsigned)F.G && ++sp < (1u << 22)) __builtin_amdgcn_s_sleep(2);
+        __builtin_amdgcn_fence(__ATOMIC_ACQUIRE, "agent"); asm volatile("s_waitcnt vmcnt(0)" ::: "memory"); }
+    __syncthreads();
     { const float* mc = (const float*)(F.wsp() + WS_MODC);
-      for (int i = F.tid; i < 3 * DM; i += NTHREADS) { const int mv = i >> 11, c = i & 2047; Am[i] = mc[(mv * 6 + MC_AM) * DM + c]; Bm[i] = mc[(mv * 6 + MC_BM) * DM + c]; } }
+      for (int i = 4 * F.tid; i < 3 * DM; i += 4 * NTHREADS) { const int mv = i >> 11, c = i & 2047; *(LAS f32x4*)(Am + i) = *(const f32x4*)(mc + (mv * 6 + MC_AM) * DM + c); *(LAS f32x4*)(Bm + i) = *(const f32x4*)(mc + (mv * 6 + MC_BM) * DM + c); } }
     __syncthreads();
     const int gw = F.vcu * NWAVES + F.wave, NGW = F.G * NWAVES;
     bf16_t* H = (bf16_t*)(F.wsp() + WS_R1);
@@ -589,7 +649,7 @@
 struct RowPref { u32x4 lo[2], hi[2]; };
 __device__ __forceinline__ void rows_issue(RowPref& p, const bf16_t* src, int tid) {
 #pragma unroll
-    for (int k = 0; k < 2; ++k) { const int task = tid + NTHREADS * k, r = task >> 3, ch = task & 7; p.lo[k] = *(const u32x4*)(src + (size_t)r * NPJ + 8 * ch); p.hi[k] = *(const u32x4*)(src + (size_t)r * NPJ + 64 + 8 * ch); }
+    for (int k = 0; k < 2; ++k) { const int task = tid + NTHREADS * k, r = task >> 3, ch = task & 7; p.lo[k] = *(const u32x4*)(src + (size_t)r * PJP + 8 * ch); p.hi[k] = *(const u32x4*)(src + (size_t)r * PJP + 64 + 8 * ch); }
 }
 template <class RW>
 __device__ __forceinline__ void rows_store(const RowPref& p, LAS unsigned char* tile, int tid, bool rope, int t0, float scale, const float (&inv8)[8], RW rw) {
@@ -612,7 +672,7 @@
 struct RetPref { RowPref q, k, v; };
 __device__ __forceinline__ void ret_issue(RetPref& p, const Ctx& F, int bg, int h, int qt) {
     const bool smp = bg >= 32; const int rowb = smp ? TP + (bg - 32) * LS : bg * LP; const bf16_t* proj = (const bf16_t*)(F.wsp() + WS_PROJ);
-    rows_issue(p.q, proj + (size_t)(rowb + qt * 128) * NPJ + O_Q + h * HD, F.tid); rows_issue(p.k, proj + (size_t)rowb * NPJ + O_K + h * HD, F.tid); rows_issue(p.v, proj + (size_t)rowb * NPJ + O_V + h * HD, F.tid);
+    rows_issue(p.q, proj + (size_t)(rowb + qt * 128) * PJP + O_Q + h * HD, F.tid); rows_issue(p.k, proj + (size_t)rowb * PJP + O_K + h * HD, F.tid); rows_issue(p.v, proj + (size_t)rowb * PJP + O_V + h * HD, F.tid);
 }
 __device__ __forceinline__ void ret_item(const Ctx& F0, RetPref& pf, int bg, int h, int qt, bool has_next, int nbg, int nh, int nqt) {
     const Ctx F = fresh(F0);
@@ -625,7 +685,7 @@
     float inv8[8];
 #pragma unroll
     for (int j = 0; j < 8; ++j) inv8[j] = exp2f(-(float)((8 * (tid & 7) + j) & 31) * 0.41524101186092029f) * 0.15915494309189535f;
-    const bf16_t* kbase = proj + (size_t)rowb * NPJ + O_K + h * HD; const bf16_t* vbase = proj + (size_t)rowb * NPJ + O_V + h * HD;
+    const bf16_t* kbase = proj + (size_t)rowb * PJP + O_K + h * HD; const bf16_t* vbase = proj + (size_t)rowb * PJP + O_V + h * HD;
     RowPref& kp = pf.k; RowPref& vp = pf.v;
     rows_store(pf.q, Qs, tid, smp, qt * 128, 1.0f, inv8, One());
     f32x16 oacc[4];
@@ -637,7 +697,7 @@
         rows_store(kp, Ks, tid, smp, kb * 128, kscale, inv8, One());
         rows_store(vp, Vs, tid, false, 0, 1.0f, inv8, One());
         __syncthreads();
-        if (kb + 1 < nkb) { rows_issue(kp, kbase + (size_t)(kb + 1) * 128 * NPJ, tid); rows_issue(vp, vbase + (size_t)(kb + 1) * 128 * NPJ, tid); }
+        if (kb + 1 < nkb) { rows_issue(kp, kbase + (size_t)(kb + 1) * 128 * PJP, tid); rows_issue(vp, vbase + (size_t)(kb + 1) * 128 * PJP, tid); }
         asm volatile("" : "+v"(lane));
 #pragma unroll
         for (int st = 0; st < 2; ++st) {
@@ -647,12 +707,23 @@
             for (int k = 0; k < 8; ++k) x = __builtin_amdgcn_mfma_f32_32x32x16_bf16(frag_row(Ks, s0, lane, k), frag_row(Qs, 32 * wm, lane, k), x, 0, 0, 0);
             const int d0 = (qt * 128 + 32 * wm + (lane & 31)) - (kb * 128 + s0 + 4 * (lane >> 5));
             unsigned pk[8];
-#pragma unroll
-            for (int i = 0; i < 16; i += 2) { float v[2];
-#pragma unroll
-                for (int e = 0; e < 2; ++e) { const int diff = d0 - (((i + e) & 3) + 8 * ((i + e) >> 2));
-                    const float d = diff > 0 ? __builtin_amdgcn_exp2f(lgf * (float)diff) : (diff < 0 ? __builtin_amdgcn_exp2f(lgb * (float)(-diff)) : 2.0f); v[e] = x[i + e] * d; }
-                pk[i >> 1] = pk2(v[0], v[1]); }
+            const int T0 = qt * 128 + 32 * wm, S0 = kb * 128 + s0;
+            if (T0 == S0) {
+#pragma unroll
+                for (int i = 0; i < 16; i += 2) { float v[2];
+#pragma unroll
+                    for (int e = 0; e < 2; ++e) { const int diff = d0 - (((i + e) & 3) + 8 * ((i + e) >> 2));
+                        const float d = diff > 0 ? __builtin_amdgcn_exp2f(lgf * (float)diff) : (diff < 0 ? __builtin_amdgcn_exp2f(lgb * (float)(-diff)) : 2.0f); v[e] = x[i + e] * d; }
+                    pk[i >> 1] = pk2(v[0], v[1]); }
+            } else {
+                const bool pos = T0 > S0;
+                const float E = __builtin_amdgcn_exp2f(pos ? lgf * (float)d0 : lgb * (float)(-d0)), r1 = __builtin_amdgcn_exp2f(pos ? -lgf : lgb);
+                const float r2 = r1 * r1, r3 = r2 * r1, r4 = r2 * r2, r8 = r4 * r4, r16 = r8 * r8;
+                const float Eb[4] = {E, E * r8, E * r16, E * (r16 * r8)};
+#pragma unroll
+                for (int i = 0; i < 16; i += 4) { const float e0 = Eb[i >> 2];
+                    pk[i >> 1] = pk2(x[i] * e0, x[i + 1] * (e0 * r1)); pk[(i >> 1) + 1] = pk2(x[i + 2] * (e0 * r2), x[i + 3] * (e0 * r3)); }
+            }
 #pragma unroll
             for (int ks2 = 0; ks2 < 2; ++ks2) {
                 bf16x8 a; { u32x4 w; w.x = pk[4 * ks2]; w.y = pk[4 * ks2 + 1]; w.z = pk[4 * ks2 + 2]; w.w = pk[4 * ks2 + 3]; a = __builtin_bit_cast(bf16x8, w); }
@@ -683,7 +754,7 @@
         }
     }
     { const int r = tid >> 2, qd = tid & 3;
-      const size_t row = (size_t)(rowb + qt * 128 + r); const bf16_t* gp = proj + row * NPJ + O_G + h * HD + 32 * qd; const float* gnp = F.inp(I_RETGN) + h * HD + 32 * qd;
+      const size_t row = (size_t)(rowb + qt * 128 + r); const bf16_t* gp = proj + row * PJP + O_G + h * HD + 32 * qd; const float* gnp = F.inp(I_RETGN) + h * HD + 32 * qd;
       u32x4 gq[4]; f32x4 gn[8];
 #pragma unroll
       for (int j = 0; j < 4; ++j) gq[j] = *(const u32x4*)(gp + 8 * j);
@@ -723,7 +794,7 @@
 #pragma unroll
     for (int j = 0; j < 8; ++j) inv8[j] = 0.f;
     f32x16 af[2], ab[2]; af[0] = (f32x16){}; af[1] = (f32x16){}; ab[0] = (f32x16){}; ab[1] = (f32x16){};
-    const bf16_t* kbase = proj + (size_t)rowb * NPJ + O_K + h * HD; const bf16_t* vbase = proj + (size_t)rowb * NPJ + O_V + h * HD;
+    const bf16_t* kbase = proj + (size_t)rowb * PJP + O_K + h * HD; const bf16_t* vbase = proj + (size_t)rowb * PJP + O_V + h * HD;
     RowPref kp, vp; rows_issue(kp, kbase, tid); rows_issue(vp, vbase, tid);
 #pragma unroll 1
     for (int kb = 0; kb < LP / 128; ++kb) {
@@ -731,7 +802,7 @@
         rows_store(kp, Kb, tid, false, 0, kscale, inv8, [=](int r) { return exp2f(lgb * (float)(kb * 128 + r)); });
         rows_store(vp, Vs, tid, false, 0, 1.0f, inv8, One());
         __syncthreads();
-        if (kb + 1 < LP / 128) { rows_issue(kp, kbase + (size_t)(kb + 1) * 128 * NPJ, tid); rows_issue(vp, vbase + (size_t)(kb + 1) * 128 * NPJ, tid); }
+        if (kb + 1 < LP / 128) { rows_issue(kp, kbase + (size_t)(kb + 1) * 128 * PJP, tid); rows_issue(vp, vbase + (size_t)(kb + 1) * 128 * PJP, tid); }
 #pragma unroll 2
         for (int ks = 0; ks < 8; ++ks) {
             const bf16x8 a_f = frag_tr<false>(Kf, 16 * ks, wm, lane), a_b = frag_tr<false>(Kb, 16 * ks, wm, lane);
@@ -761,26 +832,41 @@
     const int row = lane & 15, g = lane >> 4;
     const LAS unsigned char* abase = ft + 16 + (7 - (row & 7)) * C::CP + (C::L - 8 - 8 * (row >> 3) + 8 * g) * 2;
     if constexpr (!SMP) {
-#pragma unroll 2
-        for (int ks = 0; ks < 8; ++ks) {
-            bf16x8 b[2];
+        auto ldp = [&](int ks, bf16x8 (&a)[2], bf16x8 (&b)[2]) {
 #pragma unroll
             for (int cg = 0; cg < 2; ++cg) b[cg] = *(const LAS bf16x8*)(Ub + (16 * cg + row) * C::PU + 32 * ks + 8 * g);
 #pragma unroll
-            for (int mi = 0; mi < 2; ++mi) { const int mt = 2 * wave + mi; const bf16x8 a = *(const LAS bf16x8*)(abase + (32 * ks - 16 * mt) * 2);
-#pragma unroll
-                for (int cg = 0; cg < 2; ++cg) acc[mi][cg] = __builtin_amdgcn_mfma_f32_16x16x32_bf16(a, b[cg], acc[mi][cg], 0, 0, 0); }
-        }
+            for (int mi = 0; mi < 2; ++mi) a[mi] = *(const LAS bf16x8*)(abase + (32 * ks - 16 * (2 * wave + mi)) * 2); };
+        auto mmp = [&](const bf16x8 (&a)[2], const bf16x8 (&b)[2]) {
+#pragma unroll
+            for (int mi = 0; mi < 2; ++mi)
+#pragma unroll
+                for (int cg = 0; cg < 2; ++cg) acc[mi][cg] = __builtin_amdgcn_mfma_f32_16x16x32_bf16(a[mi], b[cg], acc[mi][cg], 0, 0, 0); };
+        bf16x8 a0[2], b0[2], a1[2], b1[2];
+        ldp(0, a0, b0);
+#pragma unroll
+        for (int ks = 0; ks < 8; ks += 2) { ldp(ks + 1, a1, b1); mmp(a0, b0); if (ks + 2 < 8) ldp(ks + 2, a0, b0); mmp(a1, b1); }
     } else {
         const int mt = wave;
-#pragma unroll 1
-        for (int d = -7; d <= 7; ++d) {
+        auto ldf = [&](int d, bf16x8 (&a)[4], bf16x8 (&b)[4]) {
             const int j = (row & 7) - d; const int brow = (j >= 0 && j < 8) ? (row & 8) + j : 16;
             const LAS bf16_t* bp = Ub + brow * C::PU + 8 * g; const LAS unsigned char* ap = abase + (-16 * mt - 128 * d) * 2;
 #pragma unroll
-            for (int ks = 0; ks < 4; ++ks) { const bf16x8 a = *(const LAS bf16x8*)(ap + 64 * ks); const bf16x8 b = *(const LAS bf16x8*)(bp + 32 * ks);
-                acc[0][0] = __builtin_amdgcn_mfma_f32_16x16x32_bf16(a, b, acc[0][0], 0, 0, 0); }
+            for (int ks = 0; ks < 4; ++ks) { a[ks] = *(const LAS bf16x8*)(ap + 64 * ks); b[ks] = *(const LAS bf16x8*)(bp + 32 * ks); } };
+        bf16x8 a0[4], b0[4], a1[4], b1[4]; f32x4 accB = {0.f, 0.f, 0.f, 0.f};
+        ldf(-7, a0, b0);
+#pragma unroll 1
+        for (int d = -7; d < 7; d += 2) {
+            ldf(d + 1, a1, b1);
+#pragma unroll
+            for (int ks = 0; ks < 4; ++ks) acc[0][0] = __builtin_amdgcn_mfma_f32_16x16x32_bf16(a0[ks], b0[ks], acc[0][0], 0, 0, 0);
+            ldf(d + 2, a0, b0);
+#pragma unroll
+            for (int ks = 0; ks < 4; ++ks) accB = __builtin_amdgcn_mfma_f32_16x16x32_bf16(a1[ks], b1[ks], accB, 0, 0, 0);
         }
+#pragma unroll
+        for (int ks = 0; ks < 4; ++ks) acc[0][0] = __builtin_amdgcn_mfma_f32_16x16x32_bf16(a0[ks], b0[ks], acc[0][0], 0, 0, 0);
+        acc[0][0] += accB;
     }
 }
 template <bool SMP> struct HyPref {
@@ -921,7 +1007,8 @@
 #pragma unroll 1
             for (int k = 0; k < 4; ++k) { const int j = j0 + k, jn = j + 1; ret_item(F, pf, j >> 4, (j >> 1) & 7, j & 1, k < 3, jn >> 4, (jn >> 1) & 7, jn & 1); } }
     }
-    for (int j = F.vcu; j < 256; j += F.G) { state_item(F, j >> 3, j & 7); __syncthreads(); }
+    if (F.G == 256) { if (F.vcu < 128) { for (int k = 0; k < 2; ++k) { const int j = 2 * F.vcu + k; state_item(F, j >> 3, j & 7); __syncthreads(); } } }
+    else for (int j = F.vcu; j < 256; j += F.G) { state_item(F, j >> 3, j & 7); __syncthreads(); }
     hyena_items<true>(F);
     hyena_items<false>(F);
 }
@@ -952,12 +1039,12 @@
 #pragma unroll
         for (int j = 0; j < 8; ++j) ss += (v[j].x * v[j].x + v[j].y * v[j].y) + (v[j].z * v[j].z + v[j].w * v[j].w);
         const float rstd = rsqrtf(wave_sum(ss) * (1.0f / DM) + 1e-6f); float s1 = 0.f;
-        f32x4* xo = (f32x4*)(F.outp() + (size_t)r * DM) + F.lane;
+        u32x2* xo = (u32x2*)((bf16_t*)(F.wsp() + WS_R2) + (size_t)r * DM) + F.lane;
 #pragma unroll
         for (int j = 0; j < 8; ++j) { const int c = 4 * F.lane + 256 * j; const f32x4 g = *(const LAS f32x4*)(Gm + mv * DM + c);
             const f32x4 x1 = xv[j] + g * (v[j] * rstd); v[j] = x1; s1 += (x1.x * x1.x + x1.y * x1.y) + (x1.z * x1.z + x1.w * x1.w); }
 #pragma unroll
-        for (int j = 0; j < 8; ++j) xo[64 * j] = v[j];
+        for (int j = 0; j < 8; ++j) { u32x2 w; w.x = pk2(v[j].x, v[j].y); w.y = pk2(v[j].z, v[j].w); xo[64 * j] = w; }
         const float rstd1 = rsqrtf(wave_sum(s1) * (1.0f / DM) + 1e-6f);
         u32x2* o = (u32x2*)(H2 + (size_t)r * DM) + F.lane;
 #pragma unroll
@@ -1027,8 +1114,9 @@
         for (int j = 0; j < 8; ++j) ss += (v[j].x * v[j].x + v[j].y * v[j].y) + (v[j].z * v[j].z + v[j].w * v[j].w);
         const float rstd = rsqrtf(wave_sum(ss) * (1.0f / DM) + 1e-6f);
         f32x4* xo = (f32x4*)(F.outp() + (size_t)r * DM) + F.lane; f32x4 xv[8];
-#pragma unroll
-        for (int j = 0; j < 8; ++j) xv[j] = xo[64 * j];
+        const u32x2* x1r = (const u32x2*)((const bf16_t*)(F.wsp() + WS_R2) + (size_t)r * DM) + F.lane;
+#pragma unroll
+        for (int j = 0; j < 8; ++j) xv[j] = bf4(x1r[64 * j]);
 #pragma unroll
         for (int j = 0; j < 8; ++j) { const int c = 4 * F.lane + 256 * j; const f32x4 g = *(const LAS f32x4*)(Gf + mv * DM + c); xv[j] = xv[j] + g * (v[j] * rstd); }
 #pragma unroll
@@ -1062,13 +1150,13 @@
           pg8::gemm_phase<pg8::EpiHyT, pg8::Order>(P.lds, g, S, E); } \
         { pg8::Gemm g; g.A0 = g.A1 = (const bf16_t*)(P.wsp() + WS_R1); g.B0 = g.B1 = (const bf16_t*)((const unsigned char*)P.outp() + OUT_WIN) + (size_t)3072 * DM; g.M = TT; g.N = NPJ; g.K = DM; \
           pg8::Order S; S.init(TT, NPJ, DM, P.G, (int)blockIdx.x, 1); \
-          pg8::EpiBf16 E{(bf16_t*)(P.wsp() + WS_PROJ), NPJ, 0}; \
-          pg8::gemm_phase<pg8::EpiBf16, pg8::Order>(P.lds, g, S, E); } }
+          pg8::EpiProj E{(bf16_t*)(P.wsp() + WS_PROJ), PJP, (bf16_t*)(P.wsp() + WS_GATE)}; \
+          pg8::gemm_phase<pg8::EpiProj, pg8::Order>(P.lds, g, S, E); } }
 #define BODY_3  { const Ctx P = phase_ctx(F); phase_D(P); }
 #define BODY_4  { const Ctx P = phase_ctx(F);   \
         pg8::Gemm g; g.A0 = (const bf16_t*)(P.wsp() + WS_R1); g.A1 = (const bf16_t*)(P.wsp() + WS_R1) + (size_t)TT * DHY; g.B0 = (const bf16_t*)(P.wsp() + WS_WBRH); g.B1 = (const bf16_t*)(P.wsp() + WS_WBRR); g.M = TT; g.N = DM; g.K = DHY; \
         pg8::Order S; S.init(TT, DM, DHY, P.G, (int)blockIdx.x, 2); S.vc2 = P.vcu; \
-        pg8::EpiMerge E{(bf16_t*)(P.wsp() + WS_R2), (const bf16_t*)(P.wsp() + WS_PROJ)}; \
+        pg8::EpiMerge E{(bf16_t*)(P.wsp() + WS_R2), (const bf16_t*)(P.wsp() + WS_GATE)}; \
         pg8::gemm_phase<pg8::EpiMerge, pg8::Order>(P.lds, g, S, E); \
         { const int n2 = (TT / 256) * (DM / 256) - P.G;        \
           if (n2 < 0 || n2 >= P.G) late_transposes(P, P.vcu, P.G); else if (P.vcu >= n2) late_transposes(P, P.vcu - n2, P.G - n2); } }
@@ -1090,7 +1178,7 @@
         pg8::EpiBf16 E{(bf16_t*)(P.wsp() + WS_FSLAB), DM, (size_t)TT * DM}; \
         pg8::gemm_phase<pg8::EpiBf16, pg8::TwoRoundOrder>(P.lds, g, S, E); }
 #define BODY_10  { const Ctx P = phase_ctx(F); phase_K(P); }
-    if constexpr (IN(0)) { BODY_0 } SEAM(0);
+    if constexpr (IN(0)) { BODY_0 }
     if constexpr (IN(1)) { BODY_1 } SEAM(1);
     if constexpr (IN(2)) { BODY_2 } SEAM(2);
     if constexpr (IN(3)) { BODY_3 } SEAM(3);
```

After: 1.428 ms, median of 2. 6.8% less time.
